# Performance work log

Measured on AMD Instinct MI355X. Metric: run time of the kernel, lower is better.

The kernel has to match this reference:

```python
"""Hybrid diffusion / flow-matching backbone over latent tokens with an un-noised context prefix.

Each of DEPTH layers: adaLN-modulated RMSNorm -> ONE combined input projection whose columns are
partitioned among three parallel head groups that all read the same normalised input:
  A: bidirectional RWKV-7 time mixing (6 heads x 64, vector-valued delta-rule state, data-dependent decay),
  B: chunked gMLP spatial gating (4 channel groups x 64, learned 128x128 position mixing per group),
  C: grouped-query attention (6 q heads / 2 kv heads x 64) with per-head q/k RMSNorm and 2-D axial rotary,
concatenated -> ONE output projection -> gated residual; then adaLN-modulated RMSNorm -> dense SwiGLU -> gated residual.
Context tokens use the same weights, are modulated by c_ctx, and only read context tokens; latent tokens read
context + latent (attention: one softmax over latent + context keys; RWKV: latent scans start from the
context's final state per direction; chunk MLP and short conv: context and latent are separate sequences).

Inputs:  x (BATCH, SEQ, D_MODEL), c (BATCH, D_MODEL), ctx (BATCH, CTX_LEN, D_MODEL), c_ctx (D_MODEL,),
         per-layer weights stacked on a leading DEPTH axis, final_norm_g (D_MODEL,).
Output:  (BATCH, SEQ, D_MODEL) latent stream after the final RMSNorm.
"""
import jax, jax.numpy as jnp
from jax import lax

D_MODEL = 1024
BATCH = 8
SEQ = 4096
DEPTH = 4

GRID_W = 64
CTX_LEN = 256
HEAD_DIM = 64
A_HEADS = 6
A_W = A_HEADS * HEAD_DIM
W_LORA = 64
A_LORA = 64
G_LORA = 128
A_COLS = 3 * A_W + W_LORA + A_LORA + G_LORA
B_GROUPS = 4
B_W = B_GROUPS * HEAD_DIM
CHUNK = 128
B_COLS = 2 * B_W
C_HEADS = 6
C_KV_HEADS = 2
C_GROUP = C_HEADS // C_KV_HEADS
C_W = C_HEADS * HEAD_DIM
C_KV_W = C_KV_HEADS * HEAD_DIM
C_COLS = C_W + 2 * C_KV_W
Q_BLOCK = 128
ROPE_THETA = 10000.0
ROPE_PAIRS = HEAD_DIM // 4
MIX_W = A_W + B_W + C_W
IN_COLS = A_COLS + B_COLS + C_COLS
D_FF = -(-8 * D_MODEL // (3 * 256)) * 256
NORM_EPS = 1e-6
GN_EPS = 64e-5


def rmsnorm(x, g):
    xf = x.astype(jnp.float32)
    y = xf * lax.rsqrt(jnp.mean(xf * xf, axis=-1, keepdims=True) + NORM_EPS)
    return (y * g.astype(jnp.float32)).astype(x.dtype)


def modulate(h, shift, scale):
    return h * (1 + scale) + shift


def swiglu(h, w1, w2):
    gate, up = jnp.split(h @ w1, 2, axis=-1)
    return (jax.nn.silu(gate) * up) @ w2


def short_conv3(z, w):
    zp = jnp.pad(z, ((0, 0), (1, 1), (0, 0)))
    return zp[:, :-2] * w[0] + zp[:, 1:-1] * w[1] + zp[:, 2:] * w[2]


def rope1d(x, ang):
    half = x.shape[-1] // 2
    cos = jnp.cos(ang).astype(x.dtype)
    sin = jnp.sin(ang).astype(x.dtype)
    x1, x2 = x[..., :half], x[..., half:]
    return jnp.concatenate([x1 * cos - x2 * sin, x2 * cos + x1 * sin], axis=-1)


def rope2d(x, ang_row, ang_col):
    half = HEAD_DIM // 2
    return jnp.concatenate([rope1d(x[..., :half], ang_row[None, :, None, :]),
                            rope1d(x[..., half:], ang_col[None, :, None, :])], axis=-1)


def heads(t):
    return t.reshape(t.shape[:-1] + (t.shape[-1] // HEAD_DIM, HEAD_DIM))


def rwkv_prepare(zA, conv, w0, w_up, a0, a_up, g_up, k_k, k_a):
    zA = short_conv3(zA, conv)
    r, k, v, wd, ad, gd = jnp.split(
        zA, [A_W, 2 * A_W, 3 * A_W, 3 * A_W + W_LORA, 3 * A_W + W_LORA + A_LORA], axis=-1)
    w_pre = (w0[:, None, None, :] + jnp.einsum('btr,drc->dbtc', jnp.tanh(wd), w_up)).astype(jnp.float32)
    decay = jnp.exp(-jnp.exp(-jax.nn.softplus(-w_pre) - 0.5))
    a = jax.nn.sigmoid(a0[:, None, None, :] + jnp.einsum('btr,drc->dbtc', ad, a_up))
    g = jax.nn.sigmoid(gd) @ g_up
    kk = heads(k * k_k).astype(jnp.float32)
    kk = kk / jnp.maximum(jnp.sqrt(jnp.sum(kk * kk, axis=-1, keepdims=True)), 1e-12)
    k_dir = k[None] * (1 + (a - 1) * k_a)
    return heads(r), heads(decay), heads(k_dir), heads(v), kk, heads(a), g


def _two_dirs(fwd, bwd):
    return jnp.moveaxis(jnp.stack([fwd, jnp.flip(bwd, axis=1)]).astype(jnp.float32), 2, 0)


def rwkv_scan(r, decay, k_dir, v, kk, a, state0):
    def step(S, inp):
        r_t, w_t, k_t, v_t, kk_t, a_t = inp
        sa = jnp.einsum('dbhij,dbhj->dbhi', S, -kk_t)
        S = S * w_t[..., None, :] + sa[..., :, None] * (kk_t * a_t)[..., None, :] + v_t[..., :, None] * k_t[..., None, :]
        return S, jnp.einsum('dbhij,dbhj->dbhi', S, r_t)
    xs = (_two_dirs(r, r), _two_dirs(decay[0], decay[1]), _two_dirs(k_dir[0], k_dir[1]),
          _two_dirs(v, v), _two_dirs(kk, kk), _two_dirs(a[0], a[1]))
    S, y = lax.scan(step, state0, xs)
    y = jnp.moveaxis(y, 0, 2)
    return y[0] + jnp.flip(y[1], axis=1), S


def rwkv_output(y_sum, r, k_dir, v, g, r_k, ln_g, ln_b, dtype):
    mu = jnp.mean(y_sum, axis=-1, keepdims=True)
    var = jnp.mean(jnp.square(y_sum - mu), axis=-1, keepdims=True)
    yn = ((y_sum - mu) * lax.rsqrt(var + GN_EPS)).reshape(y_sum.shape[:2] + (A_W,))
    yn = yn * ln_g.astype(jnp.float32) + ln_b.astype(jnp.float32)
    bonus = jnp.sum((r[None] * k_dir * r_k).astype(jnp.float32), axis=(0, -1))[..., None] * v.astype(jnp.float32)
    out = (yn + bonus.reshape(yn.shape)) * g.astype(jnp.float32)
    return out.astype(dtype)


def spatial_gate(zB, norm_g, sg_w, sg_b):
    zB = jax.nn.gelu(zB)
    u, v = jnp.split(zB, 2, axis=-1)
    n_b, t = v.shape[:2]
    v = rmsnorm(v.reshape(n_b, t, B_GROUPS, HEAD_DIM), norm_g.reshape(B_GROUPS, HEAD_DIM))
    v = v.reshape(n_b, t // CHUNK, CHUNK, B_GROUPS, HEAD_DIM)
    mixed = jnp.einsum('gpq,bnqgc->bnpgc', sg_w, v) + sg_b.T[:, :, None]
    return u * mixed.reshape(n_b, t, B_W)


def _split_qkv(zC):
    q, k, v = jnp.split(zC, [C_W, C_W + C_KV_W], axis=-1)
    return heads(q), heads(k), heads(v)


def _attend(q, keys, vals):
    s = jnp.einsum('bqhgd,bkhd->bhgqk', q, keys).astype(jnp.float32) * (HEAD_DIM ** -0.5)
    p = jax.nn.softmax(s, axis=-1).astype(vals.dtype)
    return jnp.einsum('bhgqk,bkhd->bqhgd', p, vals)


def gqa_attention(zC, zCc, q_g, k_g, ang_row, ang_col, need_ctx_out):
    q, k, v = _split_qkv(zC)
    qc, kc, vc = _split_qkv(zCc)
    q = rope2d(rmsnorm(q, q_g), ang_row, ang_col)
    k = rope2d(rmsnorm(k, k_g), ang_row, ang_col)
    kc = rmsnorm(kc, k_g)
    k_all = jnp.concatenate([k, kc], axis=1)
    v_all = jnp.concatenate([v, vc], axis=1)
    n_b, t = q.shape[:2]
    qb = q.reshape(n_b, t // Q_BLOCK, Q_BLOCK, C_KV_HEADS, C_GROUP, HEAD_DIM).swapaxes(0, 1)
    o = lax.map(lambda qblk: _attend(qblk, k_all, v_all), qb)
    o = o.swapaxes(0, 1).reshape(n_b, t, C_W)
    oc = None
    if need_ctx_out:
        qc = rmsnorm(qc, q_g).reshape(qc.shape[:2] + (C_KV_HEADS, C_GROUP, HEAD_DIM))
        oc = _attend(qc, kc, vc).reshape(qc.shape[:2] + (C_W,))
    return o, oc


def hybrid_layer(x, xc, c_act, cc_act, ang_row, ang_col, need_ctx_out,
                 n1, n2, ada_w, ada_b, w_in, conv, w0, w_up, a0, a_up, g_up, k_k, k_a, r_k,
                 ln_g, ln_b, sg_norm, sg_w, sg_b, q_g, k_g, w_out, w1, w2):
    sh1, sc1, g1, sh2, sc2, g2 = jnp.split((c_act @ ada_w + ada_b)[:, None, :], 6, axis=-1)
    shc1, scc1, gc1, shc2, scc2, gc2 = jnp.split(cc_act @ ada_w + ada_b, 6, axis=-1)
    z = modulate(rmsnorm(x, n1), sh1, sc1) @ w_in
    zc = modulate(rmsnorm(xc, n1), shc1, scc1) @ w_in
    zA, zB, zC = jnp.split(z, [A_COLS, A_COLS + B_COLS], axis=-1)
    zAc, zBc, zCc = jnp.split(zc, [A_COLS, A_COLS + B_COLS], axis=-1)

    pa = (conv, w0, w_up, a0, a_up, g_up, k_k, k_a)
    rc, dc, kdc, vcc, kkc, ac, gcA = rwkv_prepare(zAc, *pa)
    state0 = jnp.zeros((2, x.shape[0], A_HEADS, HEAD_DIM, HEAD_DIM), jnp.float32)
    yc, state_ctx = rwkv_scan(rc, dc, kdc, vcc, kkc, ac, state0)
    r, d, kd, v, kk, a, gA = rwkv_prepare(zA, *pa)
    y, _ = rwkv_scan(r, d, kd, v, kk, a, state_ctx)
    oA = rwkv_output(y, r, kd, v, gA, r_k, ln_g, ln_b, x.dtype)
    oB = spatial_gate(zB, sg_norm, sg_w, sg_b)
    oC, oCc = gqa_attention(zC, zCc, q_g, k_g, ang_row, ang_col, need_ctx_out)

    x = x + g1 * (jnp.concatenate([oA, oB, oC], axis=-1) @ w_out)
    x = x + g2 * swiglu(modulate(rmsnorm(x, n2), sh2, sc2), w1, w2)
    if need_ctx_out:
        oAc = rwkv_output(yc, rc, kdc, vcc, gcA, r_k, ln_g, ln_b, xc.dtype)
        oBc = spatial_gate(zBc, sg_norm, sg_w, sg_b)
        xc = xc + gc1 * (jnp.concatenate([oAc, oBc, oCc], axis=-1) @ w_out)
        xc = xc + gc2 * swiglu(modulate(rmsnorm(xc, n2), shc2, scc2), w1, w2)
    return x, xc


def setup_inputs(seed: int = 0) -> dict:
    key = jax.random.key(seed)
    ks = jax.random.split(key, 32)
    f32 = jnp.float32

    def nrm(k, shape, scale):
        return jax.random.normal(k, shape, f32) * scale

    conv_base = jnp.array([0.25, 0.8, 0.25], f32)[None, :, None]
    return {
        "x": nrm(ks[0], (BATCH, SEQ, D_MODEL), 1.0),
        "c": nrm(ks[1], (BATCH, D_MODEL), 1.0),
        "ctx": nrm(ks[2], (BATCH, CTX_LEN, D_MODEL), 1.0),
        "c_ctx": nrm(ks[3], (D_MODEL,), 1.0),
        "norm1_g": 1.0 + nrm(ks[4], (DEPTH, D_MODEL), 0.05),
        "norm2_g": 1.0 + nrm(ks[5], (DEPTH, D_MODEL), 0.05),
        "ada_w": nrm(ks[6], (DEPTH, D_MODEL, 6 * D_MODEL), 0.5 * D_MODEL ** -0.5),
        "ada_b": nrm(ks[7], (DEPTH, 6 * D_MODEL), 0.02),
        "w_in": nrm(ks[8], (DEPTH, D_MODEL, IN_COLS), D_MODEL ** -0.5),
        "rwkv_conv": conv_base + nrm(ks[9], (DEPTH, 3, A_COLS), 0.05),
        "rwkv_w0": jax.random.uniform(ks[10], (DEPTH, 2, A_W), f32, -5.0, 0.5),
        "rwkv_w_up": nrm(ks[11], (DEPTH, 2, W_LORA, A_W), 0.5 * W_LORA ** -0.5),
        "rwkv_a0": nrm(ks[12], (DEPTH, 2, A_W), 0.5),
        "rwkv_a_up": nrm(ks[13], (DEPTH, 2, A_LORA, A_W), 0.5 * A_LORA ** -0.5),
        "rwkv_g_up": nrm(ks[14], (DEPTH, G_LORA, A_W), G_LORA ** -0.5),
        "rwkv_k_k": 0.85 + nrm(ks[15], (DEPTH, A_W), 0.05),
        "rwkv_k_a": 1.0 + nrm(ks[16], (DEPTH, A_W), 0.05),
        "rwkv_r_k": nrm(ks[17], (DEPTH, A_HEADS, HEAD_DIM), 0.1),
        "rwkv_ln_g": 1.0 + nrm(ks[18], (DEPTH, A_W), 0.05),
        "rwkv_ln_b": nrm(ks[19], (DEPTH, A_W), 0.02),
        "sg_norm_g": 1.0 + nrm(ks[20], (DEPTH, B_W), 0.05),
        "sg_w": nrm(ks[21], (DEPTH, B_GROUPS, CHUNK, CHUNK), CHUNK ** -0.5),
        "sg_b": 1.0 + nrm(ks[22], (DEPTH, B_GROUPS, CHUNK), 0.05),
        "q_norm_g": 1.0 + nrm(ks[23], (DEPTH, HEAD_DIM), 0.05),
        "k_norm_g": 1.0 + nrm(ks[24], (DEPTH, HEAD_DIM), 0.05),
        "w_out": nrm(ks[25], (DEPTH, MIX_W, D_MODEL), MIX_W ** -0.5),
        "ffn_w1": nrm(ks[26], (DEPTH, D_MODEL, 2 * D_FF), D_MODEL ** -0.5),
        "ffn_w2": nrm(ks[27], (DEPTH, D_FF, D_MODEL), D_FF ** -0.5),
        "final_norm_g": 1.0 + nrm(ks[28], (D_MODEL,), 0.05),
    }


def reference(x, c, ctx, c_ctx, norm1_g, norm2_g, ada_w, ada_b, w_in, rwkv_conv, rwkv_w0, rwkv_w_up,
              rwkv_a0, rwkv_a_up, rwkv_g_up, rwkv_k_k, rwkv_k_a, rwkv_r_k, rwkv_ln_g, rwkv_ln_b,
              sg_norm_g, sg_w, sg_b, q_norm_g, k_norm_g, w_out, ffn_w1, ffn_w2, final_norm_g):
    n_tok = x.shape[1]
    ROWS = n_tok // GRID_W
    row = jnp.repeat(jnp.arange(ROWS, dtype=jnp.float32), GRID_W)
    col = jnp.tile(jnp.arange(GRID_W, dtype=jnp.float32), ROWS)
    inv_freq = ROPE_THETA ** (-jnp.arange(ROPE_PAIRS, dtype=jnp.float32) / ROPE_PAIRS)
    ang_row = row[:, None] * inv_freq[None, :]
    ang_col = col[:, None] * inv_freq[None, :]
    c_act = jax.nn.silu(c)
    cc_act = jax.nn.silu(c_ctx)
    xc = ctx
    for l in range(DEPTH):
        x, xc = hybrid_layer(
            x, xc, c_act, cc_act, ang_row, ang_col, l < DEPTH - 1,
            norm1_g[l], norm2_g[l], ada_w[l], ada_b[l], w_in[l], rwkv_conv[l], rwkv_w0[l], rwkv_w_up[l],
            rwkv_a0[l], rwkv_a_up[l], rwkv_g_up[l], rwkv_k_k[l], rwkv_k_a[l], rwkv_r_k[l], rwkv_ln_g[l],
            rwkv_ln_b[l], sg_norm_g[l], sg_w[l], sg_b[l], q_norm_g[l], k_norm_g[l], w_out[l], ffn_w1[l],
            ffn_w2[l])
    return rmsnorm(x, final_norm_g)
```

## Files before the change

### kernel.hip

```cpp
#include <hip/hip_runtime.h>
#include <hip/hip_bf16.h>
#include <hip/hip_cooperative_groups.h>
#include <cstdio>
namespace cg = cooperative_groups;

typedef __attribute__((ext_vector_type(8))) short bf16x8;
typedef __attribute__((ext_vector_type(4))) float f32x4;
typedef unsigned short u16;
typedef __attribute__((ext_vector_type(2))) float float2v;

#define DEV __device__ __forceinline__
DEV int tid_l() { int t = threadIdx.x; asm volatile("" : "+v"(t)); return t; }
DEV int bid_l() { int b = blockIdx.x; asm volatile("" : "+s"(b)); return b; }

constexpr int DM = 1024, NBATCH = 8, SEQ = 4096, DEPTH = 4, CTXL = 256;
constexpr int MC = NBATCH * CTXL;
constexpr int ML = NBATCH * SEQ;
constexpr int MT = MC + ML;
constexpr int INC = 2560, DFF = 2816;
constexpr int NMT = MT / 128;
#ifndef PROBE_MASK
#define PROBE_MASK 0
#endif
#define SCAN_REP 1
#define ATT_REP 1
#define SG_REP 1

struct P {
  const float *x, *c, *ctx, *c_ctx, *n1g, *n2g, *ada_w, *ada_b, *w_in, *conv, *w0, *w_up, *a0, *a_up, *g_up,
      *k_k, *k_a, *r_k, *ln_g, *ln_b, *sgn, *sg_w, *sg_b, *q_g, *k_g, *w_out, *w1, *w2, *fng;
  float* out;
  u16 *wIn, *wOut, *w1t, *w2t, *wUpT, *aUpT, *gUpT, *sgW;
  float *mods, *rope;
  int* cnt;
  float* xc;
  u16 *act, *z, *h, *vTl, *vTc;
  float *y, *bonus, *invn;
};

DEV u16 f2bf(float f) {
  unsigned u = __float_as_uint(f);
  u += 0x7fffu + ((u >> 16) & 1u);
  return (u16)(u >> 16);
}
DEV float bf2f(u16 h) { return __uint_as_float(((unsigned)h) << 16); }
DEV unsigned pk2(float a, float b) { return (unsigned)f2bf(a) | ((unsigned)f2bf(b) << 16); }
DEV float sigmoidf_(float x) { return __builtin_amdgcn_rcpf(1.f + __expf(-x)); }
DEV float siluf_(float x) { return x * __builtin_amdgcn_rcpf(1.f + __expf(-x)); }
DEV float geluf_(float x) {
  float u = 0.7978845608028654f * (x + 0.044715f * x * x * x);
  return 0.5f * x * (1.f + tanhf(u));
}
DEV int swz(int r, int ch) { return r * 128 + ((ch ^ ((r >> 1) & 7)) << 4); }

template <int CTRL>
DEV float dppf(float v) {
  return __int_as_float(__builtin_amdgcn_update_dpp(0, __float_as_int(v), CTRL, 0xF, 0xF, false));
}
DEV float red16_sum(float v) {
  v += dppf<0xB1>(v);
  v += dppf<0x4E>(v);
  v += dppf<0x141>(v);
  v += dppf<0x140>(v);
  return v;
}
DEV float red16_max(float v) {
  v = fmaxf(v, dppf<0xB1>(v));
  v = fmaxf(v, dppf<0x4E>(v));
  v = fmaxf(v, dppf<0x141>(v));
  v = fmaxf(v, dppf<0x140>(v));
  return v;
}
DEV float wave_sum(float v) {
#pragma unroll
  for (int o = 32; o >= 1; o >>= 1) v += __shfl_xor(v, o);
  return v;
}
DEV f32x4 mfma16(bf16x8 a, bf16x8 b, f32x4 c) { return __builtin_amdgcn_mfma_f32_16x16x32_bf16(a, b, c, 0, 0, 0); }

DEV void tr_tile(const float* __restrict__ src, u16* __restrict__ dst, int K, int N, int kt, int nt, bool il, float* lds) {
  const int tid = tid_l();
  const int k0 = kt * 64, n0 = nt * 64;
  {
    const int c = tid & 63, r0 = tid >> 6;
#pragma unroll 4
    for (int i = 0; i < 16; ++i) {
      int r = r0 + i * 4;
      lds[r * 65 + c] = src[(size_t)(k0 + r) * N + n0 + c];
    }
  }
  __syncthreads();
  {
    const int k = tid & 63, nn0 = tid >> 6;
#pragma unroll 4
    for (int i = 0; i < 16; ++i) {
      int n = nn0 + i * 4;
      int gn = n0 + n;
      int np = gn;
      if (il) {
        int j = gn < DFF ? gn : gn - DFF;
        np = (j >> 4) * 32 + (j & 15) + (gn < DFF ? 0 : 16);
      }
      dst[(size_t)np * K + k0 + k] = f2bf(lds[k * 65 + n]);
    }
  }
  __syncthreads();
}

DEV void phase0(const P& p, char* smem) {
  float* lds = (float*)smem;
  const int tid = tid_l();
  constexpr int C0 = 2560, C1 = C0 + 1024, C2 = C1 + 5632, C3 = C2 + 2816, C4 = C3 + 48, C5 = C4 + 48, C6 = C5 + 48,
                C7 = C6 + 64, C8 = C7 + 384, C9 = C8 + 1;
  for (int it = bid_l(); it < C9; it += gridDim.x) {
    if (it < C6) {
      const float* src; u16* dst; int K, N, kt, nt; bool il = false;
      if (it < C0) {
        int l = it / 640, r = it % 640;
        src = p.w_in + (size_t)l * 1024 * 2560; dst = p.wIn + (size_t)l * 2560 * 1024; K = 1024; N = 2560; kt = r / 40; nt = r % 40;
      } else if (it < C1) {
        int i2 = it - C0, l = i2 / 256, r = i2 % 256;
        src = p.w_out + (size_t)l * 1024 * 1024; dst = p.wOut + (size_t)l * 1024 * 1024; K = 1024; N = 1024; kt = r / 16; nt = r % 16;
      } else if (it < C2) {
        int i2 = it - C1, l = i2 / 1408, r = i2 % 1408;
        src = p.w1 + (size_t)l * 1024 * 5632; dst = p.w1t + (size_t)l * 5632 * 1024; K = 1024; N = 5632; kt = r / 88; nt = r % 88; il = true;
      } else if (it < C3) {
        int i2 = it - C2, l = i2 / 704, r = i2 % 704;
        src = p.w2 + (size_t)l * 2816 * 1024; dst = p.w2t + (size_t)l * 1024 * 2816; K = 2816; N = 1024; kt = r / 16; nt = r % 16;
      } else if (it < C4) {
        int i2 = it - C3, bb = i2 / 6;
        src = p.w_up + (size_t)bb * 64 * 384; dst = p.wUpT + (size_t)bb * 384 * 64; K = 64; N = 384; kt = 0; nt = i2 % 6;
      } else if (it < C5) {
        int i2 = it - C4, bb = i2 / 6;
        src = p.a_up + (size_t)bb * 64 * 384; dst = p.aUpT + (size_t)bb * 384 * 64; K = 64; N = 384; kt = 0; nt = i2 % 6;
      } else {
        int i2 = it - C5, l = i2 / 12, r = i2 % 12;
        src = p.g_up + (size_t)l * 128 * 384; dst = p.gUpT + (size_t)l * 384 * 128; K = 128; N = 384; kt = r / 6; nt = r % 6;
      }
      tr_tile(src, dst, K, N, kt, nt, il, lds);
    } else if (it < C7) {
      int i2 = it - C6;
      for (int i = 0; i < 16; ++i) {
        int e = i2 * 4096 + i * 256 + tid;
        p.sgW[e] = f2bf(p.sg_w[e]);
      }
    } else if (it < C8) {
      int i2 = it - C7, l = i2 / 96, cb = i2 % 96;
      for (int e = tid; e < 9 * 1024; e += 256) {
        int s = e >> 10, k = e & 1023;
        float v = s < 8 ? p.c[s * 1024 + k] : p.c_ctx[k];
        lds[e] = siluf_(v);
      }
      __syncthreads();
      const int col = tid & 63, kq = tid >> 6;
      const int n = cb * 64 + col;
      float acc[9];
#pragma unroll
      for (int s = 0; s < 9; ++s) acc[s] = 0.f;
      const float* wp = p.ada_w + (size_t)l * 1024 * 6144 + n;
#pragma unroll 4
      for (int k = kq * 256; k < kq * 256 + 256; ++k) {
        float w = wp[(size_t)k * 6144];
#pragma unroll
        for (int s = 0; s < 9; ++s) acc[s] += lds[s * 1024 + k] * w;
      }
      __syncthreads();
      float* red = lds + 9216;
#pragma unroll
      for (int s = 0; s < 9; ++s) red[(kq * 9 + s) * 64 + col] = acc[s];
      __syncthreads();
      for (int e = tid; e < 9 * 64; e += 256) {
        int s = e >> 6, cc = e & 63;
        float v = red[(0 * 9 + s) * 64 + cc] + red[(1 * 9 + s) * 64 + cc] + red[(2 * 9 + s) * 64 + cc] + red[(3 * 9 + s) * 64 + cc];
        int nn = cb * 64 + cc;
        p.mods[((size_t)l * 9 + s) * 6144 + nn] = v + p.ada_b[l * 6144 + nn];
      }
      __syncthreads();
    } else {
      for (int e = tid; e < 1024; e += 256) {
        int pos = e >> 4, i = e & 15;
        float inv = powf(10000.f, -(float)i / 16.f);
        float ang = (float)pos * inv;
        p.rope[e * 2] = cosf(ang);
        p.rope[e * 2 + 1] = sinf(ang);
      }
      if (tid < 64) p.cnt[tid] = 0;
    }
  }
}

DEV void norm_phase(const P& p, int l, const float* __restrict__ g, int shoff, int scoff, int row_lo, bool from_input) {
  const int tid = tid_l();
  const int lane = tid & 63;
  const int gw = bid_l() * 4 + (tid >> 6), nw = gridDim.x * 4;
  for (int r = row_lo + gw; r < MT; r += nw) {
    const float* src;
    if (from_input) src = r < MC ? p.ctx + (size_t)r * DM : p.x + (size_t)(r - MC) * DM;
    else src = r < MC ? p.xc + (size_t)r * DM : p.out + (size_t)(r - MC) * DM;
    const int s = r < MC ? 8 : (r - MC) >> 12;
    const float* md = p.mods + ((size_t)l * 9 + s) * 6144;
    float4 v[4];
    float ss = 0.f;
#pragma unroll
    for (int i = 0; i < 4; ++i) {
      v[i] = *(const float4*)(src + i * 256 + lane * 4);
      ss += v[i].x * v[i].x + v[i].y * v[i].y + v[i].z * v[i].z + v[i].w * v[i].w;
    }
    ss = wave_sum(ss);
    const float rstd = rsqrtf(ss * (1.f / DM) + 1e-6f);
#pragma unroll
    for (int i = 0; i < 4; ++i) {
      const int c = i * 256 + lane * 4;
      float4 gg = *(const float4*)(g + c);
      float4 sh = *(const float4*)(md + shoff + c);
      float4 sc = *(const float4*)(md + scoff + c);
      float o0 = v[i].x * rstd * gg.x * (1.f + sc.x) + sh.x;
      float o1 = v[i].y * rstd * gg.y * (1.f + sc.y) + sh.y;
      float o2 = v[i].z * rstd * gg.z * (1.f + sc.z) + sh.z;
      float o3 = v[i].w * rstd * gg.w * (1.f + sc.w) + sh.w;
      uint2 o;
      o.x = pk2(o0, o1);
      o.y = pk2(o2, o3);
      *(uint2*)(p.act + (size_t)r * DM + c) = o;
    }
  }
}

DEV void final_norm(const P& p) {
  const int tid = tid_l();
  const int lane = tid & 63;
  const int gw = bid_l() * 4 + (tid >> 6), nw = gridDim.x * 4;
  for (int r = gw; r < ML; r += nw) {
    float* src = p.out + (size_t)r * DM;
    float4 v[4];
    float ss = 0.f;
#pragma unroll
    for (int i = 0; i < 4; ++i) {
      v[i] = *(const float4*)(src + i * 256 + lane * 4);
      ss += v[i].x * v[i].x + v[i].y * v[i].y + v[i].z * v[i].z + v[i].w * v[i].w;
    }
    ss = wave_sum(ss);
    const float rstd = rsqrtf(ss * (1.f / DM) + 1e-6f);
#pragma unroll
    for (int i = 0; i < 4; ++i) {
      const int c = i * 256 + lane * 4;
      float4 gg = *(const float4*)(p.fng + c);
      float4 o;
      o.x = v[i].x * rstd * gg.x;
      o.y = v[i].y * rstd * gg.y;
      o.z = v[i].z * rstd * gg.z;
      o.w = v[i].w * rstd * gg.w;
      *(float4*)(src + c) = o;
    }
  }
}

enum { EPI_Z = 0, EPI_RES = 1, EPI_SWIGLU = 2 };

template <int EPI>
DEV void gemm_phase(const P& p, int l, const u16* __restrict__ A, int lda, const u16* __restrict__ Bt, int K, int NT,
                           int mt_lo, int goff, char* smem, int dry = 0) {
  const int tid = tid_l(), lane = tid & 63, wid = tid >> 6, wr = wid >> 1, wc = wid & 1, l15 = lane & 15, quad = lane >> 4;
  const int nmt = NMT - mt_lo;
  const int nk = K / 64;
  const int npn = NT >> 2;
  const int npatch = (nmt >> 4) * npn;
  const int tmax = ((npatch + 7) >> 3) * 512;
  for (int t = bid_l(); t < tmax; t += gridDim.x) {
    const int xcd = t & 7, sidx = t >> 3;
    const int gp = (sidx >> 6) * 8 + xcd;
    if (gp >= npatch) continue;
    const int within = sidx & 63;
    const int mt = mt_lo + (gp / npn) * 16 + (within & 15), nt = (gp % npn) * 4 + (within >> 4);
    const int m0 = mt * 128, n0 = nt * 128;
    f32x4 acc[4][4];
#pragma unroll
    for (int i = 0; i < 4; ++i)
#pragma unroll
      for (int j = 0; j < 4; ++j) acc[i][j] = f32x4{0.f, 0.f, 0.f, 0.f};
    const u16* Ag = A + (size_t)(m0 + (tid >> 3)) * lda + (tid & 7) * 8;
    const u16* Bg = Bt + (size_t)(n0 + (tid >> 3)) * K + (tid & 7) * 8;
    uint4 xa0, xa1, xa2, xa3, xb0, xb1, xb2, xb3, ya0, ya1, ya2, ya3, yb0, yb1, yb2, yb3;
#define G_GL(P, KT)                                                          \
    {                                                                        \
      const int k0_ = (KT)*64;                                               \
      P##a0 = *(const uint4*)(Ag + k0_);                                     \
      P##b0 = *(const uint4*)(Bg + k0_);                                     \
      P##a1 = *(const uint4*)(Ag + (size_t)32 * lda + k0_);                  \
      P##b1 = *(const uint4*)(Bg + (size_t)32 * K + k0_);                    \
      P##a2 = *(const uint4*)(Ag + (size_t)64 * lda + k0_);                  \
      P##b2 = *(const uint4*)(Bg + (size_t)64 * K + k0_);                    \
      P##a3 = *(const uint4*)(Ag + (size_t)96 * lda + k0_);                  \
      P##b3 = *(const uint4*)(Bg + (size_t)96 * K + k0_);                    \
    }
#define G_LS(P, BUF)                                                         \
    {                                                                        \
      char* Aw_ = smem + (BUF)*32768;                                        \
      *(uint4*)(Aw_ + swz((tid >> 3), tid & 7)) = P##a0;                     \
      *(uint4*)(Aw_ + 16384 + swz((tid >> 3), tid & 7)) = P##b0;             \
      *(uint4*)(Aw_ + swz((tid >> 3) + 32, tid & 7)) = P##a1;                \
      *(uint4*)(Aw_ + 16384 + swz((tid >> 3) + 32, tid & 7)) = P##b1;        \
      *(uint4*)(Aw_ + swz((tid >> 3) + 64, tid & 7)) = P##a2;                \
      *(uint4*)(Aw_ + 16384 + swz((tid >> 3) + 64, tid & 7)) = P##b2;        \
      *(uint4*)(Aw_ + swz((tid >> 3) + 96, tid & 7)) = P##a3;                \
      *(uint4*)(Aw_ + 16384 + swz((tid >> 3) + 96, tid & 7)) = P##b3;        \
    }
#define G_COMPUTE(BUF)                                                                                             \
    {                                                                                                              \
      const char* As = smem + (BUF)*32768;                                                                         \
      const char* Bs = As + 16384;                                                                                 \
      _Pragma("unroll") for (int kh = 0; kh < 2; ++kh) {                                                           \
        bf16x8 a[4], b[4];                                                                                         \
        _Pragma("unroll") for (int mi = 0; mi < 4; ++mi)                                                           \
            a[mi] = *(const bf16x8*)(As + swz(wr * 64 + mi * 16 + l15, kh * 4 + quad));                            \
        _Pragma("unroll") for (int ni = 0; ni < 4; ++ni)                                                           \
            b[ni] = *(const bf16x8*)(Bs + swz(wc * 64 + ni * 16 + l15, kh * 4 + quad));                            \
        _Pragma("unroll") for (int mi = 0; mi < 4; ++mi)                                                           \
            _Pragma("unroll") for (int ni = 0; ni < 4; ++ni) acc[mi][ni] = mfma16(a[mi], b[ni], acc[mi][ni]);      \
      }                                                                                                            \
    }
    G_GL(x, 0);
    G_GL(y, 1);
    G_LS(x, 0);
    if (2 < nk) G_GL(x, 2);
    __syncthreads();
    for (int kt = 0; kt < nk; kt += 2) {
      G_COMPUTE(0);
      G_LS(y, 1);
      if (kt + 3 < nk) G_GL(y, kt + 3);
      __syncthreads();
      G_COMPUTE(1);
      if (kt + 2 < nk) G_LS(x, 0);
      if (kt + 4 < nk) G_GL(x, kt + 4);
      __syncthreads();
    }
#undef G_GL
#undef G_LS
#undef G_COMPUTE
    if (dry) {
      if (acc[0][0][0] == 1.2345e33f) p.bonus[0] = acc[1][1][1] + acc[2][2][2] + acc[3][3][3];
      continue;
    }
    const int cw0 = n0 + wc * 64;
    if constexpr (EPI == EPI_Z) {
      if (cw0 < 1920) {
#pragma unroll
        for (int mi = 0; mi < 4; ++mi)
#pragma unroll
          for (int j = 0; j < 4; ++j) {
            const int r = m0 + wr * 64 + mi * 16 + quad * 4 + j;
#pragma unroll
            for (int ni = 0; ni < 4; ++ni) p.z[(size_t)r * INC + cw0 + ni * 16 + l15] = f2bf(acc[mi][ni][j]);
            __builtin_amdgcn_sched_barrier(0);
          }
      } else {
        const int hh = (cw0 - 1920) >> 6;
        if (hh < 8) {
          const float* gp = (hh < 6 ? p.q_g : p.k_g) + l * 64;
          float gv[4];
#pragma unroll
          for (int ni = 0; ni < 4; ++ni) gv[ni] = gp[ni * 16 + l15];
          const float qs = hh < 6 ? 0.125f : 1.f;
#pragma unroll
          for (int mi = 0; mi < 4; ++mi)
#pragma unroll
            for (int j = 0; j < 4; ++j) {
              const int r = m0 + wr * 64 + mi * 16 + quad * 4 + j;
              float ss = 0.f;
#pragma unroll
              for (int ni = 0; ni < 4; ++ni) ss += acc[mi][ni][j] * acc[mi][ni][j];
              ss = red16_sum(ss);
              const float rstd = rsqrtf(ss * (1.f / 64.f) + 1e-6f);
              float yv[4];
#pragma unroll
              for (int ni = 0; ni < 4; ++ni) yv[ni] = acc[mi][ni][j] * rstd * gv[ni];
              if (r >= MC) {
                const int tt = (r - MC) & 4095;
                const int prow = tt >> 6, pcol = tt & 63;
                const float2 cr = *(const float2*)(p.rope + (prow * 16 + l15) * 2);
                const float2 cc = *(const float2*)(p.rope + (pcol * 16 + l15) * 2);
                float a0 = yv[0] * cr.x - yv[1] * cr.y, a1 = yv[1] * cr.x + yv[0] * cr.y;
                float a2 = yv[2] * cc.x - yv[3] * cc.y, a3 = yv[3] * cc.x + yv[2] * cc.y;
                yv[0] = a0; yv[1] = a1; yv[2] = a2; yv[3] = a3;
              }
#pragma unroll
              for (int ni = 0; ni < 4; ++ni) p.z[(size_t)r * INC + cw0 + ni * 16 + l15] = f2bf(yv[ni] * qs);
              __builtin_amdgcn_sched_barrier(0);
            }
        } else {
          const int kvh = hh - 8;
#pragma unroll
          for (int mi = 0; mi < 4; ++mi) {
            const int r0 = m0 + wr * 64 + mi * 16 + quad * 4;
#pragma unroll
            for (int ni = 0; ni < 4; ++ni) {
              const int d = ni * 16 + l15;
              uint2 o;
              o.x = pk2(acc[mi][ni][0], acc[mi][ni][1]);
              o.y = pk2(acc[mi][ni][2], acc[mi][ni][3]);
              if (r0 < MC) {
                const int b = r0 >> 8, tt = r0 & 255;
                *(uint2*)(p.vTc + ((size_t)((b * 2 + kvh) * 64 + d)) * CTXL + tt) = o;
              } else {
                const int rr = r0 - MC;
                const int b = rr >> 12, tt = rr & 4095;
                *(uint2*)(p.vTl + ((size_t)((b * 2 + kvh) * 64 + d)) * SEQ + tt) = o;
              }
            }
          }
        }
      }
    } else if constexpr (EPI == EPI_RES) {
      const int s = m0 < MC ? 8 : (m0 - MC) >> 12;
      const float* gate = p.mods + ((size_t)l * 9 + s) * 6144 + goff;
      float gv[4];
#pragma unroll
      for (int ni = 0; ni < 4; ++ni) gv[ni] = gate[cw0 + ni * 16 + l15];
#pragma unroll
      for (int mi = 0; mi < 4; ++mi)
#pragma unroll
        for (int j = 0; j < 4; ++j) {
          const int r = m0 + wr * 64 + mi * 16 + quad * 4 + j;
          const float* src;
          if (l == 0 && goff == 2048) src = r < MC ? p.ctx + (size_t)r * DM : p.x + (size_t)(r - MC) * DM;
          else src = r < MC ? p.xc + (size_t)r * DM : p.out + (size_t)(r - MC) * DM;
          float* dst = r < MC ? p.xc + (size_t)r * DM : p.out + (size_t)(r - MC) * DM;
#pragma unroll
          for (int ni = 0; ni < 4; ++ni) {
            const int c = cw0 + ni * 16 + l15;
            dst[c] = src[c] + gv[ni] * acc[mi][ni][j];
          }
          __builtin_amdgcn_sched_barrier(0);
        }
    } else {
      const int hc0 = (n0 >> 1) + wc * 32;
#pragma unroll
      for (int mi = 0; mi < 4; ++mi)
#pragma unroll
        for (int j = 0; j < 4; ++j) {
          const int r = m0 + wr * 64 + mi * 16 + quad * 4 + j;
#pragma unroll
          for (int pp = 0; pp < 2; ++pp) {
            float gt = acc[mi][2 * pp][j], up = acc[mi][2 * pp + 1][j];
            p.h[(size_t)r * DFF + hc0 + pp * 16 + l15] = f2bf(siluf_(gt) * up);
          }
          __builtin_amdgcn_sched_barrier(0);
        }
    }
  }
}

template <int LPR>
DEV float red_lpr(float v) {
  v += dppf<0xB1>(v);
  v += dppf<0x4E>(v);
  if (LPR >= 8) v += dppf<0x141>(v);
  if (LPR >= 16) v += dppf<0x140>(v);
  return v;
}

constexpr int SCAN_ITEMS = 192;

DEV float red8_sum(float v) {
  v += dppf<0xB1>(v);
  v += dppf<0x4E>(v);
  v += dppf<0x141>(v);
  return v;
}
DEV float tanh_fast(float x) {
  float e = __expf(2.f * x);
  return 1.f - 2.f * __builtin_amdgcn_rcpf(1.f + e);
}

struct ChunkPos { int len, rowbase, tlo; };
DEV ChunkPos chunk_pos(int c, int d, int b) {
  ChunkPos cp;
  const int s0 = c * 16;
  int pos0;
  if (s0 < 256) { cp.len = 256; pos0 = s0; cp.rowbase = b * 256; }
  else { cp.len = 4096; pos0 = s0 - 256; cp.rowbase = MC + b * 4096; }
  cp.tlo = d ? (cp.len - 16 - pos0) : pos0;
  return cp;
}

constexpr int SC_R = 0, SC_KD = 12288, SC_V = 24576, SC_W = 30720, SC_KA = 38912, SC_NKK = 47104;

DEV void cvt8(const uint4 u, float4& lo, float4& hi) {
  lo.x = __uint_as_float(u.x << 16); lo.y = __uint_as_float(u.x & 0xffff0000u);
  lo.z = __uint_as_float(u.y << 16); lo.w = __uint_as_float(u.y & 0xffff0000u);
  hi.x = __uint_as_float(u.z << 16); hi.y = __uint_as_float(u.z & 0xffff0000u);
  hi.z = __uint_as_float(u.w << 16); hi.w = __uint_as_float(u.w & 0xffff0000u);
}

DEV void scan_item(const P& p, int l, int item, char* smem) {
  const int tid = tid_l(), lane = tid & 63, wid = tid >> 6, l15 = lane & 15, quad = lane >> 4;
  const int scan = item >> 1, part = item & 1;
  const int d = scan / 48, b = (scan % 48) / 6, h = scan % 6;
  const int rloc = tid >> 3, jq = tid & 7;
  const int irow = part * 32 + rloc;
  const int j0 = jq * 8;

  const int c_ts = (tid & 127) >> 3, c_ch = tid & 7;
  const int c_col = (tid < 128 ? 0 : 384) + h * 64 + c_ch * 8;
  const int v_ts = tid >> 2, v_ch = tid & 3;
  const int v_col = 768 + h * 64 + part * 32 + v_ch * 8;

  const int n2 = wid * 16 + l15;
  bf16x8 bW[2], bA[2];
  {
    const u16* wb = p.wUpT + ((size_t)(l * 2 + d) * 384 + h * 64 + n2) * 64 + quad * 8;
    const u16* ab = p.aUpT + ((size_t)(l * 2 + d) * 384 + h * 64 + n2) * 64 + quad * 8;
    bW[0] = *(const bf16x8*)(wb);
    bW[1] = *(const bf16x8*)(wb + 32);
    bA[0] = *(const bf16x8*)(ab);
    bA[1] = *(const bf16x8*)(ab + 32);
  }
  const float w0v = p.w0[(size_t)(l * 2 + d) * 384 + h * 64 + n2];
  const float a0v = p.a0[(size_t)(l * 2 + d) * 384 + h * 64 + n2];
  const float kkc = p.k_k[l * 384 + h * 64 + n2], kac = p.k_a[l * 384 + h * 64 + n2], rkc = p.r_k[l * 384 + h * 64 + n2];

  float2v S2[4];
#pragma unroll
  for (int j = 0; j < 4; ++j) S2[j] = float2v{0.f, 0.f};
  uint4 g_rk, g_v;
  bf16x8 g_wd0, g_wd1, g_ad0, g_ad1;
  float g_inv[4];

#define SC_GLOAD1(CC)                                                                                  \
  {                                                                                                    \
    const ChunkPos cp_ = chunk_pos((CC), d, b);                                                        \
    g_rk = *(const uint4*)(p.z + (size_t)(cp_.rowbase + cp_.tlo + c_ts) * INC + c_col);                \
    if (tid < 64) g_v = *(const uint4*)(p.z + (size_t)(cp_.rowbase + cp_.tlo + v_ts) * INC + v_col);  \
  }
#define SC_GLOAD2(CC)                                                                                  \
  {                                                                                                    \
    const ChunkPos cp_ = chunk_pos((CC), d, b);                                                        \
    const u16* rp_ = p.z + (size_t)(cp_.rowbase + cp_.tlo + l15) * INC + 1152 + quad * 8;              \
    g_wd0 = *(const bf16x8*)(rp_);                                                                     \
    g_wd1 = *(const bf16x8*)(rp_ + 32);                                                                \
    g_ad0 = *(const bf16x8*)(rp_ + 64);                                                                \
    g_ad1 = *(const bf16x8*)(rp_ + 96);                                                                \
    _Pragma("unroll") for (int j = 0; j < 4; ++j)                                                      \
      g_inv[j] = p.invn[(size_t)(cp_.rowbase + cp_.tlo + quad * 4 + j) * 8 + h];                       \
  }
#define SC_STAGE1(CC)                                                                                  \
  {                                                                                                    \
    const int i3_ = (CC) % 3;                                                                          \
    float4 lo_, hi_;                                                                                   \
    cvt8(g_rk, lo_, hi_);                                                                              \
    float* dst_ = (float*)(smem + (tid < 128 ? SC_R : SC_KD) + i3_ * 4096) + c_ts * 64 + c_ch * 8;     \
    *(float4*)dst_ = lo_;                                                                              \
    *(float4*)(dst_ + 4) = hi_;                                                                        \
    if (tid < 64) {                                                                                    \
      cvt8(g_v, lo_, hi_);                                                                             \
      float* dv_ = (float*)(smem + SC_V + i3_ * 2048) + v_ts * 32 + v_ch * 8;                          \
      *(float4*)dv_ = lo_;                                                                             \
      *(float4*)(dv_ + 4) = hi_;                                                                       \
    }                                                                                                  \
  }
#define SC_STAGE2(CC)                                                                                  \
  {                                                                                                    \
    const int i3_ = (CC) % 3, i2_ = (CC)&1;                                                            \
    const ChunkPos cp_ = chunk_pos((CC), d, b);                                                        \
    f32x4 accW = f32x4{0.f, 0.f, 0.f, 0.f}, accA = f32x4{0.f, 0.f, 0.f, 0.f};                          \
    accW = mfma16(g_wd0, bW[0], accW);                                                                 \
    accW = mfma16(g_wd1, bW[1], accW);                                                                 \
    accA = mfma16(g_ad0, bA[0], accA);                                                                 \
    accA = mfma16(g_ad1, bA[1], accA);                                                                 \
    float bon_[4];                                                                                     \
    _Pragma("unroll") for (int j = 0; j < 4; ++j) {                                                    \
      const int ts = quad * 4 + j;                                                                     \
      float* kdp = (float*)(smem + SC_KD + i3_ * 4096) + ts * 64 + n2;                                 \
      const float kv = *kdp;                                                                           \
      const float rv = *((const float*)(smem + SC_R + i3_ * 4096) + ts * 64 + n2);                     \
      const float sg = sigmoidf_(w0v + accW[j]);                                                       \
      const float wv = __expf(-0.6065306597126334f * sg);                                              \
      const float av = sigmoidf_(a0v + accA[j]);                                                       \
      const float kn = kv * kkc * g_inv[j];                                                            \
      const float kd = kv * (1.f + (av - 1.f) * kac);                                                  \
      *((float*)(smem + SC_W + i2_ * 4096) + ts * 64 + n2) = wv;                                       \
      *((float*)(smem + SC_NKK + i2_ * 4096) + ts * 64 + n2) = -kn;                                    \
      *((float*)(smem + SC_KA + i2_ * 4096) + ts * 64 + n2) = kn * av;                                 \
      *kdp = kd;                                                                                       \
      bon_[j] = rv * kd * rkc;                                                                         \
    }                                                                                                  \
    _Pragma("unroll") for (int j = 0; j < 4; ++j) bon_[j] = red16_sum(bon_[j]);                        \
    if (l15 == 0 && part == 0) {                                                                       \
      _Pragma("unroll") for (int j = 0; j < 4; ++j)                                                    \
        p.bonus[(size_t)(cp_.rowbase + cp_.tlo + quad * 4 + j) * 48 + (d * 6 + h) * 4 + wid] = bon_[j]; \
    }                                                                                                  \
  }

  SC_GLOAD1(0);
  SC_GLOAD2(0);
  SC_STAGE1(0);
  SC_GLOAD1(1);
  __syncthreads();
  SC_STAGE2(0);
  SC_STAGE1(1);
  SC_GLOAD1(2);
  SC_GLOAD2(1);
  __syncthreads();

  for (int c = 0; c < 272; ++c) {
    {
      const int i3 = c % 3, i2 = c & 1;
      const ChunkPos cp = chunk_pos(c, d, b);
      const float* pW = (const float*)(smem + SC_W + i2 * 4096) + j0;
      const float* pN = (const float*)(smem + SC_NKK + i2 * 4096) + j0;
      const float* pA = (const float*)(smem + SC_KA + i2 * 4096) + j0;
      const float* pD = (const float*)(smem + SC_KD + i3 * 4096) + j0;
      const float* pR = (const float*)(smem + SC_R + i3 * 4096) + j0;
      const float* pV = (const float*)(smem + SC_V + i3 * 2048) + rloc;
      float* yp = p.y + ((size_t)d * MT + cp.rowbase + cp.tlo) * 384 + h * 64 + irow;
      float2v yk0 = float2v{0.f, 0.f};
      float4 cw0, cw1, cn0, cn1, ca0, ca1, cd0, cd1, cr0, cr1;
      float cvi;
#define SC_LD(TS, W0, W1, N0, N1, A0, A1, D0, D1, R0, R1, VI)                                   \
      W0 = *(const float4*)(pW + (TS)*64); W1 = *(const float4*)(pW + (TS)*64 + 4);              \
      N0 = *(const float4*)(pN + (TS)*64); N1 = *(const float4*)(pN + (TS)*64 + 4);              \
      A0 = *(const float4*)(pA + (TS)*64); A1 = *(const float4*)(pA + (TS)*64 + 4);              \
      D0 = *(const float4*)(pD + (TS)*64); D1 = *(const float4*)(pD + (TS)*64 + 4);              \
      R0 = *(const float4*)(pR + (TS)*64); R1 = *(const float4*)(pR + (TS)*64 + 4);              \
      VI = pV[(TS)*32];
      {
        const int ts0 = d ? 15 : 0;
        SC_LD(ts0, cw0, cw1, cn0, cn1, ca0, ca1, cd0, cd1, cr0, cr1, cvi)
      }
#pragma unroll
      for (int si = 0; si < 16; ++si) {
        float4 xw0, xw1, xn0, xn1, xa0, xa1, xd0, xd1, xr0, xr1;
        float xvi = 0.f;
        if (si + 1 < 16) {
          const int tsn = d ? 14 - si : si + 1;
          SC_LD(tsn, xw0, xw1, xn0, xn1, xa0, xa1, xd0, xd1, xr0, xr1, xvi)
        }
        float2v sa2 = S2[0] * float2v{cn0.x, cn0.y};
        sa2 = S2[1] * float2v{cn0.z, cn0.w} + sa2;
        sa2 = S2[2] * float2v{cn1.x, cn1.y} + sa2;
        sa2 = S2[3] * float2v{cn1.z, cn1.w} + sa2;
        const float sa = red8_sum(sa2.x + sa2.y);
        const float2v sav = float2v{sa, sa}, viv = float2v{cvi, cvi};
        S2[0] = S2[0] * float2v{cw0.x, cw0.y} + (sav * float2v{ca0.x, ca0.y} + viv * float2v{cd0.x, cd0.y});
        S2[1] = S2[1] * float2v{cw0.z, cw0.w} + (sav * float2v{ca0.z, ca0.w} + viv * float2v{cd0.z, cd0.w});
        S2[2] = S2[2] * float2v{cw1.x, cw1.y} + (sav * float2v{ca1.x, ca1.y} + viv * float2v{cd1.x, cd1.y});
        S2[3] = S2[3] * float2v{cw1.z, cw1.w} + (sav * float2v{ca1.z, ca1.w} + viv * float2v{cd1.z, cd1.w});
        float2v y2 = S2[0] * float2v{cr0.x, cr0.y};
        y2 = S2[1] * float2v{cr0.z, cr0.w} + y2;
        y2 = S2[2] * float2v{cr1.x, cr1.y} + y2;
        y2 = S2[3] * float2v{cr1.z, cr1.w} + y2;
        const float yv = red8_sum(y2.x + y2.y);
        if (si < 8) yk0.x = (jq == si) ? yv : yk0.x;
        else yk0.y = (jq == si - 8) ? yv : yk0.y;
        if (si + 1 < 16) {
          cw0 = xw0; cw1 = xw1; cn0 = xn0; cn1 = xn1; ca0 = xa0; ca1 = xa1; cd0 = xd0; cd1 = xd1; cr0 = xr0; cr1 = xr1; cvi = xvi;
        }
      }
#undef SC_LD
      {
        const int tsa = d ? 15 - jq : jq, tsb = d ? 7 - jq : 8 + jq;
        yp[(size_t)tsa * 384] = yk0.x;
        yp[(size_t)tsb * 384] = yk0.y;
      }
    }
    if (c + 1 < 272) SC_STAGE2(c + 1);
    if (c + 2 < 272) SC_STAGE1(c + 2);
    if (c + 3 < 272) SC_GLOAD1(c + 3);
    if (c + 2 < 272) SC_GLOAD2(c + 2);
    __syncthreads();
  }
#undef SC_GLOAD1
#undef SC_GLOAD2
#undef SC_STAGE1
#undef SC_STAGE2
}

DEV void attn_item(const P& p, int item, char* smem) {
  const int tid = tid_l(), lane = tid & 63, wid = tid >> 6, l15 = lane & 15, quad = lane >> 4;
  bool lat = item < 1536;
  int b, hq, qb;
  if (lat) { b = item / 192; int rem = item % 192; hq = rem / 32; qb = rem % 32; }
  else { int i2 = item - 1536; b = i2 / 12; int rem = i2 % 12; hq = rem / 2; qb = rem % 2; }
  const int kvh = hq / 3;
  const int qrow0 = lat ? MC + b * 4096 + qb * 128 : b * 256 + qb * 128;
  const int nkt = lat ? 68 : 4;
  const float LOG2E = 1.4426950408889634f;

  bf16x8 qf[2][2];
#pragma unroll
  for (int mi = 0; mi < 2; ++mi)
#pragma unroll
    for (int ks = 0; ks < 2; ++ks)
      qf[mi][ks] = *(const bf16x8*)(p.z + (size_t)(qrow0 + wid * 32 + mi * 16 + l15) * INC + 1920 + hq * 64 + ks * 32 + quad * 8);

  f32x4 O[2][4];
  float mrow[2][4], lpart[2][4];
#pragma unroll
  for (int mi = 0; mi < 2; ++mi) {
#pragma unroll
    for (int nd = 0; nd < 4; ++nd) O[mi][nd] = f32x4{0.f, 0.f, 0.f, 0.f};
#pragma unroll
    for (int j = 0; j < 4; ++j) { mrow[mi][j] = -1e30f; lpart[mi][j] = 0.f; }
  }
  char* Ps = smem + 32768 + wid * 4096;
  const int lrow = tid >> 3, lch = tid & 7;
  uint4 rk0, rk1, rv0, rv1;
#define ATT_GLOAD(KT)                                                                         \
  {                                                                                           \
    const int kt_ = (KT);                                                                     \
    const u16* kp;                                                                            \
    const u16* vp;                                                                            \
    int vstride;                                                                              \
    if (lat && kt_ < 64) {                                                                    \
      kp = p.z + (size_t)(MC + b * 4096 + kt_ * 64) * INC + 2304 + kvh * 64;                  \
      vp = p.vTl + (size_t)((b * 2 + kvh) * 64) * SEQ + kt_ * 64;                             \
      vstride = SEQ;                                                                          \
    } else {                                                                                  \
      const int kc = lat ? kt_ - 64 : kt_;                                                    \
      kp = p.z + (size_t)(b * 256 + kc * 64) * INC + 2304 + kvh * 64;                         \
      vp = p.vTc + (size_t)((b * 2 + kvh) * 64) * CTXL + kc * 64;                             \
      vstride = CTXL;                                                                         \
    }                                                                                         \
    rk0 = *(const uint4*)(kp + (size_t)(lrow)*INC + lch * 8);                                 \
    rk1 = *(const uint4*)(kp + (size_t)(lrow + 32) * INC + lch * 8);                          \
    rv0 = *(const uint4*)(vp + (size_t)(lrow)*vstride + lch * 8);                             \
    rv1 = *(const uint4*)(vp + (size_t)(lrow + 32) * vstride + lch * 8);                      \
  }
#define ATT_LSTORE(BUF)                                     \
  {                                                         \
    char* Kb_ = smem + (BUF)*16384;                         \
    *(uint4*)(Kb_ + swz(lrow, lch)) = rk0;                  \
    *(uint4*)(Kb_ + swz(lrow + 32, lch)) = rk1;             \
    *(uint4*)(Kb_ + 8192 + swz(lrow, lch)) = rv0;           \
    *(uint4*)(Kb_ + 8192 + swz(lrow + 32, lch)) = rv1;      \
  }
  ATT_GLOAD(0);
  ATT_LSTORE(0);
  __syncthreads();
  for (int kt = 0; kt < nkt; ++kt) {
    const int buf = kt & 1;
    if (kt + 1 < nkt) ATT_GLOAD(kt + 1);
    const char* Kb = smem + buf * 16384;
    const char* Vb = Kb + 8192;
    f32x4 Sx[2][4];
#pragma unroll
    for (int mi = 0; mi < 2; ++mi)
#pragma unroll
      for (int ni = 0; ni < 4; ++ni) Sx[mi][ni] = f32x4{0.f, 0.f, 0.f, 0.f};
#pragma unroll
    for (int ks = 0; ks < 2; ++ks) {
      bf16x8 kf[4];
#pragma unroll
      for (int ni = 0; ni < 4; ++ni) kf[ni] = *(const bf16x8*)(Kb + swz(ni * 16 + l15, ks * 4 + quad));
#pragma unroll
      for (int mi = 0; mi < 2; ++mi)
#pragma unroll
        for (int ni = 0; ni < 4; ++ni) Sx[mi][ni] = mfma16(qf[mi][ks], kf[ni], Sx[mi][ni]);
    }
#pragma unroll
    for (int mi = 0; mi < 2; ++mi)
#pragma unroll
      for (int j = 0; j < 4; ++j) {
        float mx = fmaxf(fmaxf(Sx[mi][0][j], Sx[mi][1][j]), fmaxf(Sx[mi][2][j], Sx[mi][3][j]));
        mx = red16_max(mx);
        const float mnew = fmaxf(mrow[mi][j], mx);
        const float alpha = __builtin_amdgcn_exp2f((mrow[mi][j] - mnew) * LOG2E);
        mrow[mi][j] = mnew;
        const float mb = mnew * LOG2E;
        float ps = 0.f;
        const int prow = mi * 16 + quad * 4 + j;
#pragma unroll
        for (int ni = 0; ni < 4; ++ni) {
          float pv = __builtin_amdgcn_exp2f(Sx[mi][ni][j] * LOG2E - mb);
          ps += pv;
          *(u16*)(Ps + swz(prow, ni * 2 + (l15 >> 3)) + (l15 & 7) * 2) = f2bf(pv);
        }
        lpart[mi][j] = lpart[mi][j] * alpha + ps;
#pragma unroll
        for (int nd = 0; nd < 4; ++nd) O[mi][nd][j] *= alpha;
      }
    __builtin_amdgcn_fence(__ATOMIC_RELEASE, "wavefront");
    __builtin_amdgcn_wave_barrier();
    __builtin_amdgcn_fence(__ATOMIC_ACQUIRE, "wavefront");
#pragma unroll
    for (int ks = 0; ks < 2; ++ks) {
      bf16x8 pf[2], vf[4];
#pragma unroll
      for (int mi = 0; mi < 2; ++mi) pf[mi] = *(const bf16x8*)(Ps + swz(mi * 16 + l15, ks * 4 + quad));
#pragma unroll
      for (int nd = 0; nd < 4; ++nd) vf[nd] = *(const bf16x8*)(Vb + swz(nd * 16 + l15, ks * 4 + quad));
#pragma unroll
      for (int mi = 0; mi < 2; ++mi)
#pragma unroll
        for (int nd = 0; nd < 4; ++nd) O[mi][nd] = mfma16(pf[mi], vf[nd], O[mi][nd]);
    }
    if (kt + 1 < nkt) ATT_LSTORE(buf ^ 1);
    __syncthreads();
  }
#pragma unroll
  for (int mi = 0; mi < 2; ++mi)
#pragma unroll
    for (int j = 0; j < 4; ++j) {
      const float lsum = red16_sum(lpart[mi][j]);
      const float inv = 1.f / lsum;
      const int r = qrow0 + wid * 32 + mi * 16 + quad * 4 + j;
#pragma unroll
      for (int nd = 0; nd < 4; ++nd) p.act[(size_t)r * DM + 640 + hq * 64 + nd * 16 + l15] = f2bf(O[mi][nd][j] * inv);
    }
}

DEV void sgate_item(const P& p, int l, int ck, int g, char* smem) {
  const int tid = tid_l(), lane = tid & 63, wid = tid >> 6, l15 = lane & 15, quad = lane >> 4;
  const int m0 = ck * 128;
  u16* sVT = (u16*)smem;
  {
    const int q = tid >> 1, half = tid & 1;
    const u16* src = p.z + (size_t)(m0 + q) * INC + 1408 + 256 + g * 64 + half * 32;
    float v[32];
    float ss = 0.f;
#pragma unroll
    for (int cidx = 0; cidx < 4; ++cidx) {
      uint4 u = *(const uint4*)(src + cidx * 8);
      unsigned uu[4] = {u.x, u.y, u.z, u.w};
#pragma unroll
      for (int e = 0; e < 4; ++e) {
        float f0 = geluf_(bf2f((u16)(uu[e] & 0xffff)));
        float f1 = geluf_(bf2f((u16)(uu[e] >> 16)));
        v[cidx * 8 + e * 2] = f0;
        v[cidx * 8 + e * 2 + 1] = f1;
        ss += f0 * f0 + f1 * f1;
      }
    }
    ss += __shfl_xor(ss, 1);
    const float rstd = rsqrtf(ss * (1.f / 64.f) + 1e-6f);
    const float* gn = p.sgn + l * 256 + g * 64 + half * 32;
#pragma unroll
    for (int e = 0; e < 32; ++e) sVT[(half * 32 + e) * 136 + q] = f2bf(v[e] * rstd * gn[e]);
  }
  __syncthreads();
  f32x4 acc[2][4];
#pragma unroll
  for (int mi = 0; mi < 2; ++mi)
#pragma unroll
    for (int ni = 0; ni < 4; ++ni) acc[mi][ni] = f32x4{0.f, 0.f, 0.f, 0.f};
  const u16* Wg = p.sgW + (size_t)(l * 4 + g) * 128 * 128;
#pragma unroll
  for (int ks = 0; ks < 4; ++ks) {
    bf16x8 a[2], bb[4];
#pragma unroll
    for (int mi = 0; mi < 2; ++mi) a[mi] = *(const bf16x8*)(Wg + (size_t)(wid * 32 + mi * 16 + l15) * 128 + ks * 32 + quad * 8);
#pragma unroll
    for (int ni = 0; ni < 4; ++ni) bb[ni] = *(const bf16x8*)(sVT + (ni * 16 + l15) * 136 + ks * 32 + quad * 8);
#pragma unroll
    for (int mi = 0; mi < 2; ++mi)
#pragma unroll
      for (int ni = 0; ni < 4; ++ni) acc[mi][ni] = mfma16(a[mi], bb[ni], acc[mi][ni]);
  }
#pragma unroll
  for (int mi = 0; mi < 2; ++mi)
#pragma unroll
    for (int j = 0; j < 4; ++j) {
      const int pr = wid * 32 + mi * 16 + quad * 4 + j;
      const float bias = p.sg_b[(size_t)(l * 4 + g) * 128 + pr];
#pragma unroll
      for (int ni = 0; ni < 4; ++ni) {
        const int c = ni * 16 + l15;
        float u = geluf_(bf2f(p.z[(size_t)(m0 + pr) * INC + 1408 + g * 64 + c]));
        p.act[(size_t)(m0 + pr) * DM + 384 + g * 64 + c] = f2bf(u * (acc[mi][ni][j] + bias));
      }
    }
  __syncthreads();
}

DEV void mix_phase(const P& p, int l, char* smem, int cidx) {
  __shared__ int s_item;
  const bool last = (l == DEPTH - 1);
  const int n_attn = last ? 1536 : 1632;
  const int ck_lo = last ? 16 : 0;
  const int n_sg = (NMT - ck_lo) * 4;
  const int total = SCAN_ITEMS + n_attn + n_sg;
  const int bid = bid_l();
  bool first = bid < SCAN_ITEMS;
  for (;;) {
    int it;
    if (first) {
      it = bid;
      first = false;
    } else {
      if (tid_l() == 0) s_item = SCAN_ITEMS + atomicAdd(p.cnt + cidx, 1);
      __syncthreads();
      it = s_item;
      __syncthreads();
    }
    if (it >= total) break;
    if (it < SCAN_ITEMS) {
      int nr = SCAN_REP; asm volatile("" : "+s"(nr));
      for (int rr = 0; rr < nr; ++rr) scan_item(p, l, it, smem);
    } else if (it < SCAN_ITEMS + n_attn) {
      int nr = ATT_REP; asm volatile("" : "+s"(nr));
      for (int rr = 0; rr < nr; ++rr) { attn_item(p, it - SCAN_ITEMS, smem); __syncthreads(); }
    } else {
      int i2 = it - SCAN_ITEMS - n_attn;
      int nr = SG_REP; asm volatile("" : "+s"(nr));
      for (int rr = 0; rr < nr; ++rr) sgate_item(p, l, ck_lo + (i2 >> 2), i2 & 3, smem);
    }
  }
}

DEV void apost_phase(const P& p, int l, int mt_lo, char* smem) {
  const int tid = tid_l(), lane = tid & 63, wid = tid >> 6, l15 = lane & 15, quad = lane >> 4;
  for (int mt = mt_lo + bid_l(); mt < NMT; mt += gridDim.x) {
    const int m0 = mt * 128;
    bf16x8 a[2][4];
#pragma unroll
    for (int mi = 0; mi < 2; ++mi)
#pragma unroll
      for (int ks = 0; ks < 4; ++ks)
        a[mi][ks] = *(const bf16x8*)(p.z + (size_t)(m0 + wid * 32 + mi * 16 + l15) * INC + 1280 + ks * 32 + quad * 8);
#pragma unroll 1
    for (int hh = 0; hh < 6; ++hh) {
      f32x4 acc[2][4];
#pragma unroll
      for (int mi = 0; mi < 2; ++mi)
#pragma unroll
        for (int ni = 0; ni < 4; ++ni) acc[mi][ni] = f32x4{0.f, 0.f, 0.f, 0.f};
#pragma unroll
      for (int ks = 0; ks < 4; ++ks) {
        bf16x8 bb[4];
#pragma unroll
        for (int ni = 0; ni < 4; ++ni)
          bb[ni] = *(const bf16x8*)(p.gUpT + ((size_t)l * 384 + hh * 64 + ni * 16 + l15) * 128 + ks * 32 + quad * 8);
#pragma unroll
        for (int mi = 0; mi < 2; ++mi)
#pragma unroll
          for (int ni = 0; ni < 4; ++ni) acc[mi][ni] = mfma16(a[mi][ks], bb[ni], acc[mi][ni]);
      }
      float lg[4], lb[4];
#pragma unroll
      for (int ni = 0; ni < 4; ++ni) {
        const int c = hh * 64 + ni * 16 + l15;
        lg[ni] = p.ln_g[l * 384 + c];
        lb[ni] = p.ln_b[l * 384 + c];
      }
#pragma unroll
      for (int mi = 0; mi < 2; ++mi)
#pragma unroll
        for (int j = 0; j < 4; ++j) {
          const int r = m0 + wid * 32 + mi * 16 + quad * 4 + j;
          float ys[4], vv[4];
          float sm = 0.f;
#pragma unroll
          for (int ni = 0; ni < 4; ++ni) {
            const int c = hh * 64 + ni * 16 + l15;
            ys[ni] = p.y[(size_t)r * 384 + c] + p.y[((size_t)MT + r) * 384 + c];
            vv[ni] = bf2f(p.z[(size_t)r * INC + 768 + c]);
            sm += ys[ni];
          }
          const float4 bq0 = *(const float4*)(p.bonus + (size_t)r * 48 + hh * 4);
          const float4 bq1 = *(const float4*)(p.bonus + (size_t)r * 48 + (6 + hh) * 4);
          const float bon = (bq0.x + bq0.y) + (bq0.z + bq0.w) + (bq1.x + bq1.y) + (bq1.z + bq1.w);
          sm = red16_sum(sm);
          const float mean = sm * (1.f / 64.f);
          float vs = 0.f;
#pragma unroll
          for (int ni = 0; ni < 4; ++ni) { ys[ni] -= mean; vs += ys[ni] * ys[ni]; }
          vs = red16_sum(vs);
          const float rstd = rsqrtf(vs * (1.f / 64.f) + 64e-5f);
#pragma unroll
          for (int ni = 0; ni < 4; ++ni) {
            const int c = hh * 64 + ni * 16 + l15;
            float o = (ys[ni] * rstd * lg[ni] + lb[ni] + bon * vv[ni]) * acc[mi][ni][j];
            p.act[(size_t)r * DM + c] = f2bf(o);
          }
          __builtin_amdgcn_sched_barrier(0);
        }
    }
  }
}

DEV uint2 ld8(const u16* q) { return *(const uint2*)q; }
DEV void up4(const uint2 u, float (&f)[4]) {
  f[0] = __uint_as_float(u.x << 16); f[1] = __uint_as_float(u.x & 0xffff0000u);
  f[2] = __uint_as_float(u.y << 16); f[3] = __uint_as_float(u.y & 0xffff0000u);
}
DEV void prep_phase(const P& p, int l, cg::grid_group& grid) {
  const int tid = tid_l(), lane = tid & 63, l15 = lane & 15;
  const int nb = gridDim.x, bid = bid_l();
  const int rpb = (((MT + nb - 1) / nb) + 3) & ~3;
  const int ra = bid * rpb;
  const int rb = min(ra + rpb, MT);
  const bool active = ra < MT;
  const bool has1 = tid < 96;
  const int col0 = tid * 4, col1 = 1024 + tid * 4;
  uint2 hp0 = make_uint2(0, 0), hn0 = hp0, hp1 = hp0, hn1 = hp0;
  if (active) {
    if (ra > 0) { hp0 = ld8(p.z + (size_t)(ra - 1) * INC + col0); if (has1) hp1 = ld8(p.z + (size_t)(ra - 1) * INC + col1); }
    if (rb < MT) { hn0 = ld8(p.z + (size_t)rb * INC + col0); if (has1) hn1 = ld8(p.z + (size_t)rb * INC + col1); }
  }
  grid.sync();
  if (!active) return;
  const float* cw = p.conv + (size_t)l * 3 * 1408;
#pragma unroll 1
  for (int pass = 0; pass < 2; ++pass) {
    if (pass == 1 && !has1) break;
    const int col = pass ? col1 : col0;
    const int typ = col < 1152 ? 0 : (col < 1216 ? 1 : (col < 1280 ? 0 : 2));
    const bool isk = col >= 384 && col < 768;
    float c0[4], c1[4], c2[4], kk4[4];
#pragma unroll
    for (int e = 0; e < 4; ++e) {
      c0[e] = cw[col + e]; c1[e] = cw[1408 + col + e]; c2[e] = cw[2816 + col + e];
      kk4[e] = isk ? p.k_k[l * 384 + (col - 384) + e] : 0.f;
    }
    const int hh = isk ? (col - 384) >> 6 : 0;
    u16* zc = p.z + col;
    uint2 prev = pass ? hp1 : hp0;
    const uint2 halo_n = pass ? hn1 : hn0;
    uint2 cur = ld8(zc + (size_t)ra * INC);
    for (int r = ra; r < rb; r += 4) {
      uint2 nx[4];
#pragma unroll
      for (int q = 0; q < 4; ++q) {
        const int rr = r + 1 + q;
        nx[q] = rr < rb ? ld8(zc + (size_t)rr * INC) : halo_n;
      }
#pragma unroll
      for (int q = 0; q < 4; ++q) {
        const int rr = r + q;
        const uint2 xp = q == 0 ? prev : (q == 1 ? cur : nx[q - 2]);
        const uint2 xc = q == 0 ? cur : nx[q - 1];
        const uint2 xn = nx[q];
        const int tt = rr < MC ? (rr & 255) : ((rr - MC) & 4095);
        const int len = rr < MC ? 256 : 4096;
        const float mp = tt > 0 ? 1.f : 0.f, mn = tt < len - 1 ? 1.f : 0.f;
        float fp[4], fc[4], fn[4], o[4];
        up4(xp, fp); up4(xc, fc); up4(xn, fn);
#pragma unroll
        for (int e = 0; e < 4; ++e) {
          float v = fc[e] * c1[e] + mp * (fp[e] * c0[e]) + mn * (fn[e] * c2[e]);
          if (typ == 1) v = tanh_fast(v);
          else if (typ == 2) v = sigmoidf_(v);
          o[e] = v;
        }
        if (isk) {
          float q0 = o[0] * kk4[0], q1 = o[1] * kk4[1], q2 = o[2] * kk4[2], q3 = o[3] * kk4[3];
          float ss = red16_sum(q0 * q0 + q1 * q1 + q2 * q2 + q3 * q3);
          if (l15 == 0 && rr < rb) p.invn[(size_t)rr * 8 + hh] = 1.f / fmaxf(sqrtf(ss), 1e-12f);
        }
        if (rr < rb) *(uint2*)(zc + (size_t)rr * INC) = make_uint2(pk2(o[0], o[1]), pk2(o[2], o[3]));
      }
      prev = nx[2];
      cur = nx[3];
    }
  }
}

__global__ void __launch_bounds__(256, 2) fwd_megakernel(P p, int ph_lo, int ph_hi) {
  __shared__ __attribute__((aligned(16))) char smem[65536 - 64];
  cg::grid_group grid = cg::this_grid();
  for (int ph = ph_lo; ph < ph_hi; ++ph) {
    if (ph > ph_lo) grid.sync();
    if (ph == 0) { phase0(p, smem); continue; }
    if (ph == 1 + 8 * DEPTH) { final_norm(p); continue; }
    const int l = (ph - 1) >> 3, sub = (ph - 1) & 7;
    const bool last = (l == DEPTH - 1);
    const int mt_lo = last ? 16 : 0;
    int nrep = ((PROBE_MASK >> sub) & 1) ? 2 : 1;
    asm volatile("" : "+s"(nrep));
    for (int rep = 0; rep < nrep; ++rep) {
      if (rep) grid.sync();
      const int dry = (rep + 1 < nrep) ? 1 : 0;
      if (sub == 0 || sub == 5) {
        const bool n2 = sub == 5;
        norm_phase(p, l, (n2 ? p.n2g : p.n1g) + l * DM, n2 ? 3072 : 0, n2 ? 4096 : 1024, n2 ? mt_lo * 128 : 0, !n2 && l == 0);
      } else if (sub == 1) {
        gemm_phase<EPI_Z>(p, l, p.act, DM, p.wIn + (size_t)l * 2560 * 1024, 1024, 20, 0, 0, smem, dry);
      } else if (sub == 2) {
        if (rep == 0) { prep_phase(p, l, grid); grid.sync(); }
        mix_phase(p, l, smem, l + 8 * rep);
      } else if (sub == 3) {
        apost_phase(p, l, mt_lo, smem);
      } else if (sub == 4 || sub == 7) {
        const bool g4 = sub == 7;
        gemm_phase<EPI_RES>(p, l, g4 ? p.h : p.act, g4 ? DFF : DM,
                            g4 ? p.w2t + (size_t)l * 1024 * 2816 : p.wOut + (size_t)l * 1024 * 1024, g4 ? 2816 : 1024, 8, mt_lo,
                            g4 ? 5120 : 2048, smem, dry);
      } else {
        gemm_phase<EPI_SWIGLU>(p, l, p.act, DM, p.w1t + (size_t)l * 5632 * 1024, 1024, 44, mt_lo, 0, smem, dry);
      }
    }
  }
}

extern "C" void kernel_launch(void* const* d_in, const int* in_sizes, int n_in, void* d_out, int out_size, void* d_ws,
                              size_t ws_size, hipStream_t stream) {
  static int grid_blocks = 0;
  if (!grid_blocks) {
    int dev = 0, cus = 0, per_cu = 0;
    hipGetDevice(&dev);
    hipDeviceGetAttribute(&cus, hipDeviceAttributeMultiprocessorCount, dev);
    hipOccupancyMaxActiveBlocksPerMultiprocessor(&per_cu, fwd_megakernel, 256, 0);
    if (per_cu > 2) per_cu = 2;
    if (per_cu < 1) per_cu = 1;
    grid_blocks = cus * per_cu;
  }
  P p{};
  const float* const* in = (const float* const*)d_in;
  p.x = in[0]; p.c = in[1]; p.ctx = in[2]; p.c_ctx = in[3]; p.n1g = in[4]; p.n2g = in[5]; p.ada_w = in[6]; p.ada_b = in[7];
  p.w_in = in[8]; p.conv = in[9]; p.w0 = in[10]; p.w_up = in[11]; p.a0 = in[12]; p.a_up = in[13]; p.g_up = in[14];
  p.k_k = in[15]; p.k_a = in[16]; p.r_k = in[17]; p.ln_g = in[18]; p.ln_b = in[19]; p.sgn = in[20]; p.sg_w = in[21];
  p.sg_b = in[22]; p.q_g = in[23]; p.k_g = in[24]; p.w_out = in[25]; p.w1 = in[26]; p.w2 = in[27]; p.fng = in[28];
  p.out = (float*)d_out;
  char* ws = (char*)d_ws;
  size_t off = 0;
  auto take = [&](size_t bytes) { char* r = ws + off; off += (bytes + 255) & ~(size_t)255; return r; };
  p.wIn = (u16*)take((size_t)4 * 2560 * 1024 * 2);
  p.wOut = (u16*)take((size_t)4 * 1024 * 1024 * 2);
  p.w1t = (u16*)take((size_t)4 * 5632 * 1024 * 2);
  p.w2t = (u16*)take((size_t)4 * 1024 * 2816 * 2);
  p.wUpT = (u16*)take((size_t)8 * 384 * 64 * 2);
  p.aUpT = (u16*)take((size_t)8 * 384 * 64 * 2);
  p.gUpT = (u16*)take((size_t)4 * 384 * 128 * 2);
  p.sgW = (u16*)take((size_t)16 * 128 * 128 * 2);
  p.mods = (float*)take((size_t)4 * 9 * 6144 * 4);
  p.rope = (float*)take(2048 * 4);
  p.cnt = (int*)take(256);
  p.xc = (float*)take((size_t)MC * DM * 4);
  p.act = (u16*)take((size_t)MT * DM * 2);
  p.z = (u16*)take((size_t)MT * DFF * 2);
  p.h = p.z;
  p.vTl = (u16*)take((size_t)16 * 64 * SEQ * 2);
  p.vTc = (u16*)take((size_t)16 * 64 * CTXL * 2);
  p.y = (float*)take((size_t)2 * MT * 384 * 4);
  p.bonus = (float*)take((size_t)MT * 48 * 4);
  p.invn = (float*)take((size_t)MT * 8 * 4);
  if (off > ws_size) { fprintf(stderr, "workspace too small: need %zu have %zu\n", off, ws_size); return; }
  int ph_lo = 0, ph_hi = 2 + 8 * DEPTH;
  void* args[] = {&p, &ph_lo, &ph_hi};
  hipError_t e = hipLaunchCooperativeKernel((void*)fwd_megakernel, dim3(grid_blocks), dim3(256), args, 0, stream);
  if (e != hipSuccess) fprintf(stderr, "cooperative launch failed: %s (grid %d)\n", hipGetErrorString(e), grid_blocks);
}
```

Measured before the change: 12.67 ms.

## Batch norm row loads, prefetch next GEMM tile, retune scan and apost splits

Norm and final-norm phases now load four rows per wave before reducing, which raises memory-level parallelism. The GEMM loop prefetches the first two K-slabs of the next tile before the current tile's epilogue, overlapping global loads with stores. The RWKV scan is parameterised by lanes-per-row, keeps 8, and raises wave priority during the scan. The apost phase splits work per (tile, head) for finer load balance, at the cost of reloading the A fragments six times. The changes also add new probe-mask hooks, and they raise register pressure.

```diff
diff --git a/kernel.hip b/kernel.hip
--- a/kernel.hip
+++ b/kernel.hip
@@ -193,35 +193,46 @@
   const int tid = tid_l();
   const int lane = tid & 63;
   const int gw = bid_l() * 4 + (tid >> 6), nw = gridDim.x * 4;
-  for (int r = row_lo + gw; r < MT; r += nw) {
-    const float* src;
-    if (from_input) src = r < MC ? p.ctx + (size_t)r * DM : p.x + (size_t)(r - MC) * DM;
-    else src = r < MC ? p.xc + (size_t)r * DM : p.out + (size_t)(r - MC) * DM;
-    const int s = r < MC ? 8 : (r - MC) >> 12;
-    const float* md = p.mods + ((size_t)l * 9 + s) * 6144;
-    float4 v[4];
-    float ss = 0.f;
-#pragma unroll
-    for (int i = 0; i < 4; ++i) {
-      v[i] = *(const float4*)(src + i * 256 + lane * 4);
-      ss += v[i].x * v[i].x + v[i].y * v[i].y + v[i].z * v[i].z + v[i].w * v[i].w;
-    }
-    ss = wave_sum(ss);
-    const float rstd = rsqrtf(ss * (1.f / DM) + 1e-6f);
-#pragma unroll
-    for (int i = 0; i < 4; ++i) {
-      const int c = i * 256 + lane * 4;
-      float4 gg = *(const float4*)(g + c);
-      float4 sh = *(const float4*)(md + shoff + c);
-      float4 sc = *(const float4*)(md + scoff + c);
-      float o0 = v[i].x * rstd * gg.x * (1.f + sc.x) + sh.x;
-      float o1 = v[i].y * rstd * gg.y * (1.f + sc.y) + sh.y;
-      float o2 = v[i].z * rstd * gg.z * (1.f + sc.z) + sh.z;
-      float o3 = v[i].w * rstd * gg.w * (1.f + sc.w) + sh.w;
-      uint2 o;
-      o.x = pk2(o0, o1);
-      o.y = pk2(o2, o3);
-      *(uint2*)(p.act + (size_t)r * DM + c) = o;
+  const float* lat = from_input ? p.x : p.out;
+  const float* cx = from_input ? p.ctx : p.xc;
+  for (int r0 = row_lo + gw; r0 < MT; r0 += 4 * nw) {
+    float4 v[4][4];
+#pragma unroll
+    for (int u = 0; u < 4; ++u) {
+      const int r = r0 + u * nw;
+      if (r < MT) {
+        const float* src = r < MC ? cx + (size_t)r * DM : lat + (size_t)(r - MC) * DM;
+#pragma unroll
+        for (int i = 0; i < 4; ++i) v[u][i] = *(const float4*)(src + i * 256 + lane * 4);
+      }
+    }
+#pragma unroll
+    for (int u = 0; u < 4; ++u) {
+      const int r = r0 + u * nw;
+      if (r < MT) {
+        const int s = r < MC ? 8 : (r - MC) >> 12;
+        const float* md = p.mods + ((size_t)l * 9 + s) * 6144;
+        float ss = 0.f;
+#pragma unroll
+        for (int i = 0; i < 4; ++i) ss += v[u][i].x * v[u][i].x + v[u][i].y * v[u][i].y + v[u][i].z * v[u][i].z + v[u][i].w * v[u][i].w;
+        ss = wave_sum(ss);
+        const float rstd = rsqrtf(ss * (1.f / DM) + 1e-6f);
+#pragma unroll
+        for (int i = 0; i < 4; ++i) {
+          const int c = i * 256 + lane * 4;
+          float4 gg = *(const float4*)(g + c);
+          float4 sh = *(const float4*)(md + shoff + c);
+          float4 sc = *(const float4*)(md + scoff + c);
+          float o0 = v[u][i].x * rstd * gg.x * (1.f + sc.x) + sh.x;
+          float o1 = v[u][i].y * rstd * gg.y * (1.f + sc.y) + sh.y;
+          float o2 = v[u][i].z * rstd * gg.z * (1.f + sc.z) + sh.z;
+          float o3 = v[u][i].w * rstd * gg.w * (1.f + sc.w) + sh.w;
+          uint2 o;
+          o.x = pk2(o0, o1);
+          o.y = pk2(o2, o3);
+          *(uint2*)(p.act + (size_t)r * DM + c) = o;
+        }
+      }
     }
   }
 }
@@ -230,27 +241,37 @@
   const int tid = tid_l();
   const int lane = tid & 63;
   const int gw = bid_l() * 4 + (tid >> 6), nw = gridDim.x * 4;
-  for (int r = gw; r < ML; r += nw) {
-    float* src = p.out + (size_t)r * DM;
-    float4 v[4];
-    float ss = 0.f;
-#pragma unroll
-    for (int i = 0; i < 4; ++i) {
-      v[i] = *(const float4*)(src + i * 256 + lane * 4);
-      ss += v[i].x * v[i].x + v[i].y * v[i].y + v[i].z * v[i].z + v[i].w * v[i].w;
-    }
-    ss = wave_sum(ss);
-    const float rstd = rsqrtf(ss * (1.f / DM) + 1e-6f);
-#pragma unroll
-    for (int i = 0; i < 4; ++i) {
-      const int c = i * 256 + lane * 4;
-      float4 gg = *(const float4*)(p.fng + c);
-      float4 o;
-      o.x = v[i].x * rstd * gg.x;
-      o.y = v[i].y * rstd * gg.y;
-      o.z = v[i].z * rstd * gg.z;
-      o.w = v[i].w * rstd * gg.w;
-      *(float4*)(src + c) = o;
+  for (int r0 = gw; r0 < ML; r0 += 4 * nw) {
+    float4 v[4][4];
+#pragma unroll
+    for (int u = 0; u < 4; ++u) {
+      const int r = r0 + u * nw;
+      if (r < ML) {
+#pragma unroll
+        for (int i = 0; i < 4; ++i) v[u][i] = *(const float4*)(p.out + (size_t)r * DM + i * 256 + lane * 4);
+      }
+    }
+#pragma unroll
+    for (int u = 0; u < 4; ++u) {
+      const int r = r0 + u * nw;
+      if (r < ML) {
+        float ss = 0.f;
+#pragma unroll
+        for (int i = 0; i < 4; ++i) ss += v[u][i].x * v[u][i].x + v[u][i].y * v[u][i].y + v[u][i].z * v[u][i].z + v[u][i].w * v[u][i].w;
+        ss = wave_sum(ss);
+        const float rstd = rsqrtf(ss * (1.f / DM) + 1e-6f);
+#pragma unroll
+        for (int i = 0; i < 4; ++i) {
+          const int c = i * 256 + lane * 4;
+          float4 gg = *(const float4*)(p.fng + c);
+          float4 o;
+          o.x = v[u][i].x * rstd * gg.x;
+          o.y = v[u][i].y * rstd * gg.y;
+          o.z = v[u][i].z * rstd * gg.z;
+          o.w = v[u][i].w * rstd * gg.w;
+          *(float4*)(p.out + (size_t)r * DM + c) = o;
+        }
+      }
     }
   }
 }
@@ -266,21 +287,29 @@
   const int npn = NT >> 2;
   const int npatch = (nmt >> 4) * npn;
   const int tmax = ((npatch + 7) >> 3) * 512;
-  for (int t = bid_l(); t < tmax; t += gridDim.x) {
-    const int xcd = t & 7, sidx = t >> 3;
-    const int gp = (sidx >> 6) * 8 + xcd;
-    if (gp >= npatch) continue;
-    const int within = sidx & 63;
-    const int mt = mt_lo + (gp / npn) * 16 + (within & 15), nt = (gp % npn) * 4 + (within >> 4);
-    const int m0 = mt * 128, n0 = nt * 128;
+#define G_MAP(T, OK, M0, N0)                                                                        \
+  {                                                                                                 \
+    const int xcd_ = (T)&7, sidx_ = (T) >> 3;                                                       \
+    const int gp_ = (sidx_ >> 6) * 8 + xcd_;                                                        \
+    OK = (T) < tmax && gp_ < npatch;                                                                \
+    const int within_ = sidx_ & 63;                                                                 \
+    M0 = (mt_lo + (gp_ / npn) * 16 + (within_ & 15)) * 128;                                         \
+    N0 = ((gp_ % npn) * 4 + (within_ >> 4)) * 128;                                                  \
+  }
+  uint4 xa0, xa1, xa2, xa3, xb0, xb1, xb2, xb3, ya0, ya1, ya2, ya3, yb0, yb1, yb2, yb3;
+  int t = bid_l();
+  bool have;
+  int m0, n0;
+  G_MAP(t, have, m0, n0);
+  const u16* Ag = A + (size_t)(m0 + (tid >> 3)) * lda + (tid & 7) * 8;
+  const u16* Bg = Bt + (size_t)(n0 + (tid >> 3)) * K + (tid & 7) * 8;
+  bool primed = false;
+  while (have) {
     f32x4 acc[4][4];
 #pragma unroll
     for (int i = 0; i < 4; ++i)
 #pragma unroll
       for (int j = 0; j < 4; ++j) acc[i][j] = f32x4{0.f, 0.f, 0.f, 0.f};
-    const u16* Ag = A + (size_t)(m0 + (tid >> 3)) * lda + (tid & 7) * 8;
-    const u16* Bg = Bt + (size_t)(n0 + (tid >> 3)) * K + (tid & 7) * 8;
-    uint4 xa0, xa1, xa2, xa3, xb0, xb1, xb2, xb3, ya0, ya1, ya2, ya3, yb0, yb1, yb2, yb3;
 #define G_GL(P, KT)                                                          \
     {                                                                        \
       const int k0_ = (KT)*64;                                               \
@@ -319,8 +348,10 @@
             _Pragma("unroll") for (int ni = 0; ni < 4; ++ni) acc[mi][ni] = mfma16(a[mi], b[ni], acc[mi][ni]);      \
       }                                                                                                            \
     }
-    G_GL(x, 0);
-    G_GL(y, 1);
+    if (!primed) {
+      G_GL(x, 0);
+      G_GL(y, 1);
+    }
     G_LS(x, 0);
     if (2 < nk) G_GL(x, 2);
     __syncthreads();
@@ -334,21 +365,28 @@
       if (kt + 4 < nk) G_GL(x, kt + 4);
       __syncthreads();
     }
-#undef G_GL
-#undef G_LS
-#undef G_COMPUTE
+    const int em0 = m0, en0 = n0;
+    t += gridDim.x;
+    G_MAP(t, have, m0, n0);
+    if (have) {
+      Ag = A + (size_t)(m0 + (tid >> 3)) * lda + (tid & 7) * 8;
+      Bg = Bt + (size_t)(n0 + (tid >> 3)) * K + (tid & 7) * 8;
+      G_GL(x, 0);
+      G_GL(y, 1);
+      primed = true;
+    }
     if (dry) {
       if (acc[0][0][0] == 1.2345e33f) p.bonus[0] = acc[1][1][1] + acc[2][2][2] + acc[3][3][3];
       continue;
     }
-    const int cw0 = n0 + wc * 64;
+    const int cw0 = en0 + wc * 64;
     if constexpr (EPI == EPI_Z) {
       if (cw0 < 1920) {
 #pragma unroll
         for (int mi = 0; mi < 4; ++mi)
 #pragma unroll
           for (int j = 0; j < 4; ++j) {
-            const int r = m0 + wr * 64 + mi * 16 + quad * 4 + j;
+            const int r = em0 + wr * 64 + mi * 16 + quad * 4 + j;
 #pragma unroll
             for (int ni = 0; ni < 4; ++ni) p.z[(size_t)r * INC + cw0 + ni * 16 + l15] = f2bf(acc[mi][ni][j]);
             __builtin_amdgcn_sched_barrier(0);
@@ -365,7 +403,7 @@
           for (int mi = 0; mi < 4; ++mi)
 #pragma unroll
             for (int j = 0; j < 4; ++j) {
-              const int r = m0 + wr * 64 + mi * 16 + quad * 4 + j;
+              const int r = em0 + wr * 64 + mi * 16 + quad * 4 + j;
               float ss = 0.f;
 #pragma unroll
               for (int ni = 0; ni < 4; ++ni) ss += acc[mi][ni][j] * acc[mi][ni][j];
@@ -391,7 +429,7 @@
           const int kvh = hh - 8;
 #pragma unroll
           for (int mi = 0; mi < 4; ++mi) {
-            const int r0 = m0 + wr * 64 + mi * 16 + quad * 4;
+            const int r0 = em0 + wr * 64 + mi * 16 + quad * 4;
 #pragma unroll
             for (int ni = 0; ni < 4; ++ni) {
               const int d = ni * 16 + l15;
@@ -411,7 +449,7 @@
         }
       }
     } else if constexpr (EPI == EPI_RES) {
-      const int s = m0 < MC ? 8 : (m0 - MC) >> 12;
+      const int s = em0 < MC ? 8 : (em0 - MC) >> 12;
       const float* gate = p.mods + ((size_t)l * 9 + s) * 6144 + goff;
       float gv[4];
 #pragma unroll
@@ -420,7 +458,7 @@
       for (int mi = 0; mi < 4; ++mi)
 #pragma unroll
         for (int j = 0; j < 4; ++j) {
-          const int r = m0 + wr * 64 + mi * 16 + quad * 4 + j;
+          const int r = em0 + wr * 64 + mi * 16 + quad * 4 + j;
           const float* src;
           if (l == 0 && goff == 2048) src = r < MC ? p.ctx + (size_t)r * DM : p.x + (size_t)(r - MC) * DM;
           else src = r < MC ? p.xc + (size_t)r * DM : p.out + (size_t)(r - MC) * DM;
@@ -433,12 +471,12 @@
           __builtin_amdgcn_sched_barrier(0);
         }
     } else {
-      const int hc0 = (n0 >> 1) + wc * 32;
+      const int hc0 = (en0 >> 1) + wc * 32;
 #pragma unroll
       for (int mi = 0; mi < 4; ++mi)
 #pragma unroll
         for (int j = 0; j < 4; ++j) {
-          const int r = m0 + wr * 64 + mi * 16 + quad * 4 + j;
+          const int r = em0 + wr * 64 + mi * 16 + quad * 4 + j;
 #pragma unroll
           for (int pp = 0; pp < 2; ++pp) {
             float gt = acc[mi][2 * pp][j], up = acc[mi][2 * pp + 1][j];
@@ -449,6 +487,10 @@
     }
   }
 }
+#undef G_GL
+#undef G_LS
+#undef G_COMPUTE
+#undef G_MAP
 
 template <int LPR>
 DEV float red_lpr(float v) {
@@ -459,7 +501,11 @@
   return v;
 }
 
-constexpr int SCAN_ITEMS = 192;
+constexpr int SCAN_LPR = 8;
+constexpr int SCAN_RPB = 256 / SCAN_LPR;
+constexpr int SCAN_NPART = 64 / SCAN_RPB;
+constexpr int SCAN_JL = 64 / SCAN_LPR;
+constexpr int SCAN_ITEMS = 96 * SCAN_NPART;
 
 DEV float red8_sum(float v) {
   v += dppf<0xB1>(v);
@@ -494,16 +540,17 @@
 
 DEV void scan_item(const P& p, int l, int item, char* smem) {
   const int tid = tid_l(), lane = tid & 63, wid = tid >> 6, l15 = lane & 15, quad = lane >> 4;
-  const int scan = item >> 1, part = item & 1;
+  constexpr int LPR = SCAN_LPR, RPB = SCAN_RPB, JL = SCAN_JL, NV = RPB / 8;
+  const int scan = item / SCAN_NPART, part = item % SCAN_NPART;
   const int d = scan / 48, b = (scan % 48) / 6, h = scan % 6;
-  const int rloc = tid >> 3, jq = tid & 7;
-  const int irow = part * 32 + rloc;
-  const int j0 = jq * 8;
+  const int rloc = tid / LPR, jq = tid % LPR;
+  const int irow = part * RPB + rloc;
+  const int j0 = jq * JL;
 
   const int c_ts = (tid & 127) >> 3, c_ch = tid & 7;
   const int c_col = (tid < 128 ? 0 : 384) + h * 64 + c_ch * 8;
-  const int v_ts = tid >> 2, v_ch = tid & 3;
-  const int v_col = 768 + h * 64 + part * 32 + v_ch * 8;
+  const int v_ts = tid / NV, v_ch = tid % NV;
+  const int v_col = 768 + h * 64 + part * RPB + v_ch * 8;
 
   const int n2 = wid * 16 + l15;
   bf16x8 bW[2], bA[2];
@@ -519,9 +566,9 @@
   const float a0v = p.a0[(size_t)(l * 2 + d) * 384 + h * 64 + n2];
   const float kkc = p.k_k[l * 384 + h * 64 + n2], kac = p.k_a[l * 384 + h * 64 + n2], rkc = p.r_k[l * 384 + h * 64 + n2];
 
-  float2v S2[4];
-#pragma unroll
-  for (int j = 0; j < 4; ++j) S2[j] = float2v{0.f, 0.f};
+  float2v S2[JL / 2];
+#pragma unroll
+  for (int j = 0; j < JL / 2; ++j) S2[j] = float2v{0.f, 0.f};
   uint4 g_rk, g_v;
   bf16x8 g_wd0, g_wd1, g_ad0, g_ad1;
   float g_inv[4];
@@ -530,7 +577,7 @@
   {                                                                                                    \
     const ChunkPos cp_ = chunk_pos((CC), d, b);                                                        \
     g_rk = *(const uint4*)(p.z + (size_t)(cp_.rowbase + cp_.tlo + c_ts) * INC + c_col);                \
-    if (tid < 64) g_v = *(const uint4*)(p.z + (size_t)(cp_.rowbase + cp_.tlo + v_ts) * INC + v_col);  \
+    if (tid < 16 * NV) g_v = *(const uint4*)(p.z + (size_t)(cp_.rowbase + cp_.tlo + v_ts) * INC + v_col);  \
   }
 #define SC_GLOAD2(CC)                                                                                  \
   {                                                                                                    \
@@ -551,9 +598,9 @@
     float* dst_ = (float*)(smem + (tid < 128 ? SC_R : SC_KD) + i3_ * 4096) + c_ts * 64 + c_ch * 8;     \
     *(float4*)dst_ = lo_;                                                                              \
     *(float4*)(dst_ + 4) = hi_;                                                                        \
-    if (tid < 64) {                                                                                    \
+    if (tid < 16 * NV) {                                                                               \
       cvt8(g_v, lo_, hi_);                                                                             \
-      float* dv_ = (float*)(smem + SC_V + i3_ * 2048) + v_ts * 32 + v_ch * 8;                          \
+      float* dv_ = (float*)(smem + SC_V + i3_ * 2048) + v_ts * RPB + v_ch * 8;                         \
       *(float4*)dv_ = lo_;                                                                             \
       *(float4*)(dv_ + 4) = hi_;                                                                       \
     }                                                                                                  \
@@ -591,6 +638,7 @@
     }                                                                                                  \
   }
 
+  __builtin_amdgcn_s_setprio(3);
   SC_GLOAD1(0);
   SC_GLOAD2(0);
   SC_STAGE1(0);
@@ -613,54 +661,65 @@
       const float* pR = (const float*)(smem + SC_R + i3 * 4096) + j0;
       const float* pV = (const float*)(smem + SC_V + i3 * 2048) + rloc;
       float* yp = p.y + ((size_t)d * MT + cp.rowbase + cp.tlo) * 384 + h * 64 + irow;
-      float2v yk0 = float2v{0.f, 0.f};
-      float4 cw0, cw1, cn0, cn1, ca0, ca1, cd0, cd1, cr0, cr1;
+      float yk0 = 0.f, yk1 = 0.f;
+      constexpr int NQ = JL / 4;
+      float4 cw[NQ], cn[NQ], ca[NQ], cd[NQ], cr[NQ];
       float cvi;
-#define SC_LD(TS, W0, W1, N0, N1, A0, A1, D0, D1, R0, R1, VI)                                   \
-      W0 = *(const float4*)(pW + (TS)*64); W1 = *(const float4*)(pW + (TS)*64 + 4);              \
-      N0 = *(const float4*)(pN + (TS)*64); N1 = *(const float4*)(pN + (TS)*64 + 4);              \
-      A0 = *(const float4*)(pA + (TS)*64); A1 = *(const float4*)(pA + (TS)*64 + 4);              \
-      D0 = *(const float4*)(pD + (TS)*64); D1 = *(const float4*)(pD + (TS)*64 + 4);              \
-      R0 = *(const float4*)(pR + (TS)*64); R1 = *(const float4*)(pR + (TS)*64 + 4);              \
-      VI = pV[(TS)*32];
+#define SC_LD(TS, W, N, A, D, R, VI)                                                             \
+      _Pragma("unroll") for (int q = 0; q < NQ; ++q) {                                           \
+        W[q] = *(const float4*)(pW + (TS)*64 + q * 4); N[q] = *(const float4*)(pN + (TS)*64 + q * 4); \
+        A[q] = *(const float4*)(pA + (TS)*64 + q * 4); D[q] = *(const float4*)(pD + (TS)*64 + q * 4); \
+        R[q] = *(const float4*)(pR + (TS)*64 + q * 4);                                           \
+      }                                                                                          \
+      VI = pV[(TS)*RPB];
       {
         const int ts0 = d ? 15 : 0;
-        SC_LD(ts0, cw0, cw1, cn0, cn1, ca0, ca1, cd0, cd1, cr0, cr1, cvi)
+        SC_LD(ts0, cw, cn, ca, cd, cr, cvi)
       }
 #pragma unroll
       for (int si = 0; si < 16; ++si) {
-        float4 xw0, xw1, xn0, xn1, xa0, xa1, xd0, xd1, xr0, xr1;
+        float4 xw[NQ], xn[NQ], xa[NQ], xd[NQ], xr[NQ];
         float xvi = 0.f;
         if (si + 1 < 16) {
           const int tsn = d ? 14 - si : si + 1;
-          SC_LD(tsn, xw0, xw1, xn0, xn1, xa0, xa1, xd0, xd1, xr0, xr1, xvi)
-        }
-        float2v sa2 = S2[0] * float2v{cn0.x, cn0.y};
-        sa2 = S2[1] * float2v{cn0.z, cn0.w} + sa2;
-        sa2 = S2[2] * float2v{cn1.x, cn1.y} + sa2;
-        sa2 = S2[3] * float2v{cn1.z, cn1.w} + sa2;
-        const float sa = red8_sum(sa2.x + sa2.y);
+          SC_LD(tsn, xw, xn, xa, xd, xr, xvi)
+        }
+        float2v sa2 = S2[0] * float2v{cn[0].x, cn[0].y};
+        sa2 = S2[1] * float2v{cn[0].z, cn[0].w} + sa2;
+        if constexpr (NQ == 2) {
+          sa2 = S2[2] * float2v{cn[1].x, cn[1].y} + sa2;
+          sa2 = S2[3] * float2v{cn[1].z, cn[1].w} + sa2;
+        }
+        const float sa = LPR == 16 ? red16_sum(sa2.x + sa2.y) : red8_sum(sa2.x + sa2.y);
         const float2v sav = float2v{sa, sa}, viv = float2v{cvi, cvi};
-        S2[0] = S2[0] * float2v{cw0.x, cw0.y} + (sav * float2v{ca0.x, ca0.y} + viv * float2v{cd0.x, cd0.y});
-        S2[1] = S2[1] * float2v{cw0.z, cw0.w} + (sav * float2v{ca0.z, ca0.w} + viv * float2v{cd0.z, cd0.w});
-        S2[2] = S2[2] * float2v{cw1.x, cw1.y} + (sav * float2v{ca1.x, ca1.y} + viv * float2v{cd1.x, cd1.y});
-        S2[3] = S2[3] * float2v{cw1.z, cw1.w} + (sav * float2v{ca1.z, ca1.w} + viv * float2v{cd1.z, cd1.w});
-        float2v y2 = S2[0] * float2v{cr0.x, cr0.y};
-        y2 = S2[1] * float2v{cr0.z, cr0.w} + y2;
-        y2 = S2[2] * float2v{cr1.x, cr1.y} + y2;
-        y2 = S2[3] * float2v{cr1.z, cr1.w} + y2;
-        const float yv = red8_sum(y2.x + y2.y);
-        if (si < 8) yk0.x = (jq == si) ? yv : yk0.x;
-        else yk0.y = (jq == si - 8) ? yv : yk0.y;
+#pragma unroll
+        for (int q = 0; q < NQ; ++q) {
+          S2[2 * q] = S2[2 * q] * float2v{cw[q].x, cw[q].y} + (sav * float2v{ca[q].x, ca[q].y} + viv * float2v{cd[q].x, cd[q].y});
+          S2[2 * q + 1] = S2[2 * q + 1] * float2v{cw[q].z, cw[q].w} + (sav * float2v{ca[q].z, ca[q].w} + viv * float2v{cd[q].z, cd[q].w});
+        }
+        float2v y2 = S2[0] * float2v{cr[0].x, cr[0].y};
+        y2 = S2[1] * float2v{cr[0].z, cr[0].w} + y2;
+        if constexpr (NQ == 2) {
+          y2 = S2[2] * float2v{cr[1].x, cr[1].y} + y2;
+          y2 = S2[3] * float2v{cr[1].z, cr[1].w} + y2;
+        }
+        const float yv = LPR == 16 ? red16_sum(y2.x + y2.y) : red8_sum(y2.x + y2.y);
+        if (si < LPR) yk0 = (jq == si) ? yv : yk0;
+        else yk1 = (jq == si - LPR) ? yv : yk1;
         if (si + 1 < 16) {
-          cw0 = xw0; cw1 = xw1; cn0 = xn0; cn1 = xn1; ca0 = xa0; ca1 = xa1; cd0 = xd0; cd1 = xd1; cr0 = xr0; cr1 = xr1; cvi = xvi;
+#pragma unroll
+          for (int q = 0; q < NQ; ++q) { cw[q] = xw[q]; cn[q] = xn[q]; ca[q] = xa[q]; cd[q] = xd[q]; cr[q] = xr[q]; }
+          cvi = xvi;
         }
       }
 #undef SC_LD
       {
-        const int tsa = d ? 15 - jq : jq, tsb = d ? 7 - jq : 8 + jq;
-        yp[(size_t)tsa * 384] = yk0.x;
-        yp[(size_t)tsb * 384] = yk0.y;
+        const int tsa = d ? 15 - jq : jq;
+        yp[(size_t)tsa * 384] = yk0;
+        if constexpr (LPR == 8) {
+          const int tsb = d ? 7 - jq : 8 + jq;
+          yp[(size_t)tsb * 384] = yk1;
+        }
       }
     }
     if (c + 1 < 272) SC_STAGE2(c + 1);
@@ -669,6 +728,7 @@
     if (c + 2 < 272) SC_GLOAD2(c + 2);
     __syncthreads();
   }
+  __builtin_amdgcn_s_setprio(0);
 #undef SC_GLOAD1
 #undef SC_GLOAD2
 #undef SC_STAGE1
@@ -909,7 +969,10 @@
 
 DEV void apost_phase(const P& p, int l, int mt_lo, char* smem) {
   const int tid = tid_l(), lane = tid & 63, wid = tid >> 6, l15 = lane & 15, quad = lane >> 4;
-  for (int mt = mt_lo + bid_l(); mt < NMT; mt += gridDim.x) {
+  const int nit = (NMT - mt_lo) * 6;
+  for (int it = bid_l(); it < nit; it += gridDim.x) {
+    const int mt = mt_lo + it / 6;
+    const int hh = it % 6;
     const int m0 = mt * 128;
     bf16x8 a[2][4];
 #pragma unroll
@@ -917,8 +980,7 @@
 #pragma unroll
       for (int ks = 0; ks < 4; ++ks)
         a[mi][ks] = *(const bf16x8*)(p.z + (size_t)(m0 + wid * 32 + mi * 16 + l15) * INC + 1280 + ks * 32 + quad * 8);
-#pragma unroll 1
-    for (int hh = 0; hh < 6; ++hh) {
+    {
       f32x4 acc[2][4];
 #pragma unroll
       for (int mi = 0; mi < 2; ++mi)
@@ -1060,7 +1122,11 @@
   cg::grid_group grid = cg::this_grid();
   for (int ph = ph_lo; ph < ph_hi; ++ph) {
     if (ph > ph_lo) grid.sync();
-    if (ph == 0) { phase0(p, smem); continue; }
+    if (ph == 0) {
+      phase0(p, smem);
+      if (PROBE_MASK & 256) { grid.sync(); phase0(p, smem); }
+      continue;
+    }
     if (ph == 1 + 8 * DEPTH) { final_norm(p); continue; }
     const int l = (ph - 1) >> 3, sub = (ph - 1) & 7;
     const bool last = (l == DEPTH - 1);
@@ -1069,7 +1135,7 @@
     asm volatile("" : "+s"(nrep));
     for (int rep = 0; rep < nrep; ++rep) {
       if (rep) grid.sync();
-      const int dry = (rep + 1 < nrep) ? 1 : 0;
+      const int dry = (rep + 1 < nrep && !(PROBE_MASK & 512)) ? 1 : 0;
       if (sub == 0 || sub == 5) {
         const bool n2 = sub == 5;
         norm_phase(p, l, (n2 ? p.n2g : p.n1g) + l * DM, n2 ? 3072 : 0, n2 ? 4096 : 1024, n2 ? mt_lo * 128 : 0, !n2 && l == 0);
```

After: 12.59 ms. About the same (-0.6%).
